# Kernel optimization log

Hardware: AMD Instinct MI355X
Metric: run time of the kernel (lower is better)

The kernel has to match this reference:

```python
"""One inference step (prompt group + sample group, shared weights) of a hybrid decoder layer.

Layer (sandwich-normed, parallel-branch Griffin-style merge):
  h = RMSNorm_pre(x); P = h @ w_in  (single combined input projection, columns split into
      [S5 input u (SSM_WIDTH) | conv h (CONV_WIDTH) | conv gate B | conv gate C | gate_A (D) | gate_B (D)])
  branch A: S5 diagonal complex SSM over groups of 16 channels (64-dim complex state per group,
      ZOH discretisation, associative scan), y = Re(C s) + D u, GELU, GLU to D_MODEL
  branch B: short gated conv  y = W_conv_out( B * conv3( C * h ) )  (causal depthwise width 3)
  m = sigmoid(gate_A) * yA + sigmoid(gate_B) * yB ; x = x + RMSNorm_post(m @ w_o)
  x = x + RMSNorm_post_ffn( SwiGLU( RMSNorm_pre_ffn(x) ) )
16 learned meta tokens are prepended to prompt sequences and dropped from y_prompt.

Inputs:  x_prompt (BATCH, SEQ, D_MODEL), x_sample (DEC_BATCH, DEC_SEQ, D_MODEL),
  state_ssm_re / state_ssm_im (DEPTH, DEC_BATCH, SSM_GROUPS, SSM_STATE),
  state_conv (DEPTH, DEC_BATCH, CONV_K-1, CONV_WIDTH), then weights (leading DEPTH axis).
Output tuple:
  y_prompt (BATCH, SEQ, D_MODEL), y_sample (DEC_BATCH, DEC_SEQ, D_MODEL),
  prompt_ssm_re, prompt_ssm_im (DEPTH, BATCH, SSM_GROUPS, SSM_STATE), prompt_conv (DEPTH, BATCH, CONV_K-1, CONV_WIDTH),
  sample_ssm_re, sample_ssm_im (DEPTH, DEC_BATCH, SSM_GROUPS, SSM_STATE), sample_conv (DEPTH, DEC_BATCH, CONV_K-1, CONV_WIDTH)
"""
import math
import jax, jax.numpy as jnp
from jax import lax

D_MODEL = 4096
BATCH = 4
SEQ = 2048
DEPTH = 1
DEC_BATCH = 128
DEC_SEQ = 8

N_META = 16
SSM_WIDTH = D_MODEL // 2
SSM_GROUP = 16
SSM_GROUPS = SSM_WIDTH // SSM_GROUP
SSM_STATE = 64
CONV_WIDTH = D_MODEL // 2
CONV_K = 3
D_FF = ((8 * D_MODEL + 3 * 256 - 1) // (3 * 256)) * 256
IN_COLS = SSM_WIDTH + 3 * CONV_WIDTH + 2 * D_MODEL
DT_MIN = 0.001
DT_MAX = 0.1
EPS = 1e-6


def rmsnorm(x, g):
    x32 = x.astype(jnp.float32)
    y = x32 * lax.rsqrt(jnp.mean(x32 * x32, axis=-1, keepdims=True) + EPS)
    return (y * g.astype(jnp.float32)).astype(x.dtype)


def _scan_op(left, right):
    a1, b1 = left
    a2, b2 = right
    return a1 * a2, a2 * b1 + b2


def s5_mixer(u, s0_re, s0_im, lam_re, lam_im, log_dt, b_re, b_im, c_re, c_im, d_skip):
    f32 = jnp.float32
    n, l, _ = u.shape
    u32 = u.astype(f32).reshape(n, l, SSM_GROUPS, SSM_GROUP)
    lam = lax.complex(lam_re.astype(f32), lam_im.astype(f32))
    dt = jnp.exp(log_dt.astype(f32))[:, None]
    lam_bar = jnp.exp(lam * dt)
    b_bar = ((lam_bar - 1.0) / lam)[:, :, None] * lax.complex(b_re.astype(f32), b_im.astype(f32))
    bu = jnp.einsum('nlgh,gph->nlgp', u32.astype(jnp.complex64), b_bar)
    s0 = lax.complex(s0_re.astype(f32), s0_im.astype(f32))
    bu = bu.at[:, 0].add(lam_bar * s0)
    a = jnp.broadcast_to(lam_bar, bu.shape)
    _, s = lax.associative_scan(_scan_op, (a, bu), axis=1)
    c = lax.complex(c_re.astype(f32), c_im.astype(f32))
    y = jnp.real(jnp.einsum('nlgp,ghp->nlgh', s, c)) + d_skip.astype(f32).reshape(SSM_GROUPS, SSM_GROUP) * u32
    s_last = s[:, -1]
    return y.reshape(n, l, SSM_WIDTH), jnp.real(s_last), jnp.imag(s_last)


def short_conv_mixer(h, gate_b, gate_c, conv_state, conv_w):
    l = h.shape[1]
    z = gate_c * h
    zp = jnp.concatenate([conv_state.astype(z.dtype), z], axis=1)
    y = conv_w[0] * zp[:, 0:l]
    for k in range(1, CONV_K):
        y = y + conv_w[k] * zp[:, k:k + l]
    return gate_b * y, zp[:, -(CONV_K - 1):]


def trunk_layer(x, s_re, s_im, conv_state, g_pre_mix, w_in, lam_re, lam_im, log_dt, b_re, b_im,
                c_re, c_im, ssm_d, w_glu_v, w_glu_g, conv_w, w_conv_out, w_o, g_post_mix,
                g_pre_ffn, w_ffn_gate, w_ffn_up, w_ffn_down, g_post_ffn):
    hn = rmsnorm(x, g_pre_mix)
    proj = hn @ w_in
    o1 = SSM_WIDTH
    o2 = o1 + CONV_WIDTH
    o3 = o2 + CONV_WIDTH
    o4 = o3 + CONV_WIDTH
    o5 = o4 + D_MODEL
    u = proj[..., :o1]
    ch = proj[..., o1:o2]
    cb = proj[..., o2:o3]
    cc = proj[..., o3:o4]
    ga = proj[..., o4:o5]
    gb = proj[..., o5:]
    y_ssm, ns_re, ns_im = s5_mixer(u, s_re, s_im, lam_re, lam_im, log_dt, b_re, b_im, c_re, c_im, ssm_d)
    y_ssm = jax.nn.gelu(y_ssm).astype(x.dtype)
    y_a = (y_ssm @ w_glu_v) * jax.nn.sigmoid(y_ssm @ w_glu_g)
    y_conv, n_conv = short_conv_mixer(ch, cb, cc, conv_state, conv_w)
    y_b = y_conv @ w_conv_out
    merged = jax.nn.sigmoid(ga) * y_a + jax.nn.sigmoid(gb) * y_b
    x = x + rmsnorm(merged @ w_o, g_post_mix)
    hf = rmsnorm(x, g_pre_ffn)
    f = (jax.nn.silu(hf @ w_ffn_gate) * (hf @ w_ffn_up)) @ w_ffn_down
    x = x + rmsnorm(f, g_post_ffn)
    return x, ns_re, ns_im, n_conv


def setup_inputs(seed: int = 0) -> dict:
    key = jax.random.key(seed)
    ks = jax.random.split(key, 32)
    f32 = jnp.float32

    def nrm(k, shape, scale):
        return jax.random.normal(k, shape, f32) * scale

    def gain(k, shape):
        return 1.0 + 0.02 * jax.random.normal(k, shape, f32)

    n_idx = jnp.arange(SSM_STATE, dtype=f32)
    lam_im = jnp.broadcast_to(math.pi * n_idx, (DEPTH, SSM_GROUPS, SSM_STATE)) + nrm(ks[8], (DEPTH, SSM_GROUPS, SSM_STATE), 0.01)
    return {
        'x_prompt': nrm(ks[0], (BATCH, SEQ, D_MODEL), 1.0),
        'x_sample': nrm(ks[1], (DEC_BATCH, DEC_SEQ, D_MODEL), 1.0),
        'state_ssm_re': nrm(ks[2], (DEPTH, DEC_BATCH, SSM_GROUPS, SSM_STATE), 0.1),
        'state_ssm_im': nrm(ks[3], (DEPTH, DEC_BATCH, SSM_GROUPS, SSM_STATE), 0.1),
        'state_conv': nrm(ks[4], (DEPTH, DEC_BATCH, CONV_K - 1, CONV_WIDTH), 1.0),
        'meta_tokens': nrm(ks[5], (N_META, D_MODEL), 1.0),
        'g_pre_mix': gain(ks[6], (DEPTH, D_MODEL)),
        'w_in': nrm(ks[7], (DEPTH, D_MODEL, IN_COLS), D_MODEL ** -0.5),
        'ssm_lambda_re': -0.5 + nrm(ks[9], (DEPTH, SSM_GROUPS, SSM_STATE), 0.01),
        'ssm_lambda_im': lam_im,
        'ssm_log_dt': jax.random.uniform(ks[10], (DEPTH, SSM_GROUPS), f32, math.log(DT_MIN), math.log(DT_MAX)),
        'ssm_b_re': nrm(ks[11], (DEPTH, SSM_GROUPS, SSM_STATE, SSM_GROUP), (2 * SSM_GROUP) ** -0.5),
        'ssm_b_im': nrm(ks[12], (DEPTH, SSM_GROUPS, SSM_STATE, SSM_GROUP), (2 * SSM_GROUP) ** -0.5),
        'ssm_c_re': nrm(ks[13], (DEPTH, SSM_GROUPS, SSM_GROUP, SSM_STATE), (2 * SSM_STATE) ** -0.5),
        'ssm_c_im': nrm(ks[14], (DEPTH, SSM_GROUPS, SSM_GROUP, SSM_STATE), (2 * SSM_STATE) ** -0.5),
        'ssm_d': nrm(ks[15], (DEPTH, SSM_WIDTH), 1.0),
        'w_glu_v': nrm(ks[16], (DEPTH, SSM_WIDTH, D_MODEL), SSM_WIDTH ** -0.5),
        'w_glu_g': nrm(ks[17], (DEPTH, SSM_WIDTH, D_MODEL), SSM_WIDTH ** -0.5),
        'conv_w': nrm(ks[18], (DEPTH, CONV_K, CONV_WIDTH), CONV_K ** -0.5),
        'w_conv_out': nrm(ks[19], (DEPTH, CONV_WIDTH, D_MODEL), CONV_WIDTH ** -0.5),
        'w_o': nrm(ks[20], (DEPTH, D_MODEL, D_MODEL), D_MODEL ** -0.5),
        'g_post_mix': gain(ks[21], (DEPTH, D_MODEL)),
        'g_pre_ffn': gain(ks[22], (DEPTH, D_MODEL)),
        'w_ffn_gate': nrm(ks[23], (DEPTH, D_MODEL, D_FF), D_MODEL ** -0.5),
        'w_ffn_up': nrm(ks[24], (DEPTH, D_MODEL, D_FF), D_MODEL ** -0.5),
        'w_ffn_down': nrm(ks[25], (DEPTH, D_FF, D_MODEL), D_FF ** -0.5),
        'g_post_ffn': gain(ks[26], (DEPTH, D_MODEL)),
    }


def reference(x_prompt, x_sample, state_ssm_re, state_ssm_im, state_conv, meta_tokens, g_pre_mix, w_in,
              ssm_lambda_re, ssm_lambda_im, ssm_log_dt, ssm_b_re, ssm_b_im, ssm_c_re, ssm_c_im, ssm_d,
              w_glu_v, w_glu_g, conv_w, w_conv_out, w_o, g_post_mix, g_pre_ffn, w_ffn_gate, w_ffn_up,
              w_ffn_down, g_post_ffn):
    nb = x_prompt.shape[0]
    meta = jnp.broadcast_to(meta_tokens.astype(x_prompt.dtype)[None], (nb, N_META, D_MODEL))
    xp = jnp.concatenate([meta, x_prompt], axis=1)
    xs = x_sample
    zero_s = jnp.zeros((nb, SSM_GROUPS, SSM_STATE), jnp.float32)
    zero_c = jnp.zeros((nb, CONV_K - 1, CONV_WIDTH), xp.dtype)
    p_re, p_im, p_cv, s_re, s_im, s_cv = [], [], [], [], [], []
    for i in range(DEPTH):
        lw = (g_pre_mix[i], w_in[i], ssm_lambda_re[i], ssm_lambda_im[i], ssm_log_dt[i], ssm_b_re[i],
              ssm_b_im[i], ssm_c_re[i], ssm_c_im[i], ssm_d[i], w_glu_v[i], w_glu_g[i], conv_w[i],
              w_conv_out[i], w_o[i], g_post_mix[i], g_pre_ffn[i], w_ffn_gate[i], w_ffn_up[i],
              w_ffn_down[i], g_post_ffn[i])
        xp, a_re, a_im, a_cv = trunk_layer(xp, zero_s, zero_s, zero_c, *lw)
        xs, b_re, b_im, b_cv = trunk_layer(xs, state_ssm_re[i], state_ssm_im[i], state_conv[i], *lw)
        p_re.append(a_re)
        p_im.append(a_im)
        p_cv.append(a_cv)
        s_re.append(b_re)
        s_im.append(b_im)
        s_cv.append(b_cv)
    y_prompt = xp[:, N_META:]
    return (y_prompt, xs, jnp.stack(p_re), jnp.stack(p_im), jnp.stack(p_cv),
            jnp.stack(s_re), jnp.stack(s_im), jnp.stack(s_cv))
```

## Files before the change

kernel.hip:

```cpp
#include <hip/hip_runtime.h>
#include <cstdio>
#include <cstdint>
#define MK_N_LAUNCHES 1
namespace pg8 {
#define PG8_LAS __attribute__((address_space(3)))
typedef unsigned short bf16_t;
typedef short bf16x8 __attribute__((ext_vector_type(8)));
typedef float f32x4 __attribute__((ext_vector_type(4)));
typedef unsigned u32x4 __attribute__((ext_vector_type(4)));
constexpr int BM = 256, BK = 64, HALF = 128, HTB = HALF * BK * 2  , STAGE_BYTES = 8 * HTB, NXCD = 8, WGM = 8;

__host__ __device__ __forceinline__ int lds_byte(int r, int c) { const int st = (r >> 4) * 2 + (c >> 5), rr = r & 15, cc = c & 31, ob = rr * 64 + cc * 2; return st * 1024 + (ob ^ (((ob >> 9) & 1) << 5)); }
__host__ __device__ __forceinline__ void stage_rc(int b, int& R, int& C) { const int st = b / 1024, sb = b % 1024, swz = sb ^ (((sb >> 9) & 1) << 5); R = (st >> 1) * 16 + swz / 64; C = (st & 1) * 32 + (swz % 64) / 2; }
__host__ __device__ __forceinline__ int perm32(int rho) { const int n = rho >> 4, i = rho & 15; return 8 * (i >> 2) + 4 * n + (i & 3); }

struct Unit { int pm, pn, kt0, nkt, part; };
struct Gemm { const bf16_t* A; const bf16_t* Bt; int M, N, K; };

__device__ __forceinline__ long long pack_unit(int pm, int pn, int part, int kt0, int nkt) { return (long long)(unsigned)(pm | (pn << 8) | (part << 16) | (kt0 << 20)) | ((long long)nkt << 32); }
__device__ __forceinline__ Unit unpack_unit(long long d) { const unsigned lo = (unsigned)d; Unit u; u.pm = lo & 255; u.pn = (lo >> 8) & 255; u.part = (lo >> 16) & 15; u.kt0 = lo >> 20; u.nkt = (int)(d >> 32); return u; }
template <int M_, int N_, int K_> struct StaticOrderT {
    static constexpr int nM = M_ / BM, nN = N_ / BM, nwg = nM * nN, nktf = K_ / BK;
    int G, c;
    __device__ __forceinline__ void init(int G_, int c_) { G = G_; c = c_; }
    __device__ __forceinline__ long long next(int i) const { const int L = i * G + c; return L >= nwg ? -1ll : map(L); }
    __device__ __forceinline__ int max_units() const { return (nwg + G - 1) / G; }
    __device__ __forceinline__ static long long map(int L) {
        int wgid = L; { constexpr int q = nwg / NXCD, r = nwg % NXCD; const int xcd = wgid % NXCD, off = wgid / NXCD; wgid = (xcd < r ? xcd * (q + 1) : r * (q + 1) + (xcd - r) * q) + off; }
        constexpr int nig = WGM * nN; const int gid = wgid / nig, fm = gid * WGM, gsz = (nM - fm) < WGM ? (nM - fm) : WGM;
        return pack_unit(fm + ((wgid % nig) % gsz), (wgid % nig) / gsz, 0, 0, nktf);
    }
};
template <int MW_, int M_, int N_, int K_, int SPLIT> struct TailSplitOrderT {
    typedef StaticOrderT<MW_, N_, K_> WO;
    static constexpr int nMw = MW_ / BM, nN = N_ / BM, nTail = (M_ - MW_) / BM * nN, np = K_ / BK / 2, base = np / SPLIT, rem = np % SPLIT;
    WO W; int nwhole;
    __device__ __forceinline__ void init(int G_, int c_) { W.init(G_, c_); nwhole = c_ < WO::nwg ? (WO::nwg - c_ + G_ - 1) / G_ : 0; }
    __device__ __forceinline__ long long next(int i) const {
        if (i < nwhole) return W.next(i);
        if (i != nwhole || W.c >= nTail * SPLIT) return -1ll;
        const int part = W.c % SPLIT, tu = W.c / SPLIT;
        return pack_unit(nMw + tu / nN, tu % nN, part, 2 * (part * base + (part < rem ? part : rem)), 2 * (base + (part < rem ? 1 : 0)));
    }
    __device__ __forceinline__ int max_units() const { return W.max_units() + 1; }
};
template <int M_, int N_, int K_, int SPLIT, int GRID> struct RoundsTailOrderT {
    typedef StaticOrderT<M_, N_, K_> WO;
    static constexpr int R = WO::nwg / GRID, nTail = WO::nwg % GRID, nkp = K_ / BK / SPLIT;
    static_assert(nTail * SPLIT <= GRID && nkp % 2 == 0 && nkp >= 2 && nkp * SPLIT * BK == K_, "RoundsTailOrderT geometry");
    int c;
    __device__ __forceinline__ void init(int c_) { c = c_; }
    __device__ __forceinline__ long long next(int i) const {
        if (i < R) return WO::map(i * GRID + c);
        if (i != R || c >= nTail * SPLIT) return -1ll;
        const Unit u = unpack_unit(WO::map(R * GRID + c / SPLIT)); const int part = c % SPLIT;
        return pack_unit(u.pm, u.pn, 1 + part, part * nkp, nkp);
    }
    __device__ __forceinline__ int max_units() const { return R + (nTail ? 1 : 0); }
};
__device__ __forceinline__ unsigned cvt_pk_bf16(float lo, float hi) { unsigned r; asm volatile("v_cvt_pk_bf16_f32 %0, %1, %2" : "=v"(r) : "v"(lo), "v"(hi)); return r; }
typedef float f32x2 __attribute__((ext_vector_type(2)));
struct NoHook { __device__ __forceinline__ void operator()() const {} };
typedef int i32x4 __attribute__((ext_vector_type(4)));
template <bool I8> __device__ __forceinline__ f32x4 mma1(bf16x8 b, bf16x8 a, f32x4 c) {
    if constexpr (I8) return __builtin_bit_cast(f32x4, __builtin_amdgcn_mfma_i32_16x16x64_i8(__builtin_bit_cast(i32x4, b), __builtin_bit_cast(i32x4, a), __builtin_bit_cast(i32x4, c), 0, 0, 0));
    else return __builtin_amdgcn_mfma_f32_16x16x32_bf16(b, a, c, 0, 0, 0);
}
template <class Epi, class Sched, bool ALIGN_EPI = false, bool SP2 = false, class Hook = NoHook, bool I8 = false>
__device__ __forceinline__ void gemm_phase(PG8_LAS unsigned char* lds, const Gemm g, const Sched& S, const Epi& E, const Hook& hook = Hook()) {
    const int tid = threadIdx.x, wid = __builtin_amdgcn_readfirstlane(tid >> 6), lane = tid & 63, wr = wid >> 2, wc = wid & 3, fr = lane & 15, fq = lane >> 4;
    const int K = g.K;
    unsigned voffA[2], voffB[2];
#pragma unroll
    for (int i = 0; i < 2; ++i) { int R, C; stage_rc(tid * 16 + i * 8192, R, C); const int Rb = Epi::PERM ? ((R & ~31) + perm32(R & 31)) : R;
        voffA[i] = (unsigned)(R * K + C) * 2u; voffB[i] = (unsigned)(Rb * K + C) * 2u; }
    const size_t kstep = (size_t)(BK * 2);
    const size_t hstep = (size_t)HALF * K * 2;
    const size_t tstep = 2 * hstep;
    const unsigned ldsw = (unsigned)wid * 1024u;
    const int aoff = lds_byte(wr * 64 + fr, fq * 8), boff = lds_byte(wc * 32 + fr, fq * 8);
#define PG8_SA(b, h) (((b) * 2 + (h)) * HTB)
#define PG8_SB(b, h) ((4 + (b) * 2 + (h)) * HTB)
#define PG8_STAGE(bufoff, gbase, voff) do { _Pragma("unroll") for (int _i = 0; _i < 2; ++_i) \
        __builtin_amdgcn_global_load_lds((const unsigned*)((const char*)(gbase) + (voff)[_i]), (PG8_LAS unsigned*)(lds + (bufoff) + ldsw + _i * 8192), 16, 0, 0); } while (0)
#define PG8_LDA(dst, b, h) do { _Pragma("unroll") for (int m = 0; m < 4; ++m) _Pragma("unroll") for (int k = 0; k < 2; ++k) dst[m][k] = *(const PG8_LAS bf16x8*)(lds + PG8_SA(b, h) + aoff + m * 2048 + k * 1024); } while (0)
#define PG8_LDB(dst, b, h) do { _Pragma("unroll") for (int n = 0; n < 2; ++n) _Pragma("unroll") for (int k = 0; k < 2; ++k) dst[n][k] = *(const PG8_LAS bf16x8*)(lds + PG8_SB(b, h) + boff + n * 2048 + k * 1024); } while (0)
#define PG8_MMA(ai, bj, At, Bt) do { __builtin_amdgcn_s_setprio(1); _Pragma("unroll") for (int k = 0; k < 2; ++k) _Pragma("unroll") for (int m = 0; m < 4; ++m) _Pragma("unroll") for (int n = 0; n < 2; ++n) \
        acc[ai][bj][m][n] = mma1<I8>(Bt[n][k], At[m][k], acc[ai][bj][m][n]); __builtin_amdgcn_s_setprio(0); } while (0)
#define PG8_WAIT_V(n) asm volatile("s_waitcnt vmcnt(" #n ")" ::: "memory")
#define PG8_WAIT_L(n) asm volatile("s_waitcnt lgkmcnt(" #n ")" ::: "memory")
#define PG8_BAR __builtin_amdgcn_s_barrier()
#define PG8_SCHED __builtin_amdgcn_sched_barrier(0)
    int ui = 0, c_pm, c_pn, c_kt0, c_nkt, c_part;
    int nhook = S.max_units() - 1;
    { const long long d0 = S.next(0); if (d0 < 0) { for (; nhook > 0; --nhook) hook(); return; } const Unit u0 = unpack_unit(d0); c_pm = u0.pm; c_pn = u0.pn; c_kt0 = u0.kt0; c_nkt = u0.nkt; c_part = u0.part; }
    f32x4 acc[2][2][4][2];
#pragma unroll
    for (int a = 0; a < 2; ++a)
#pragma unroll
        for (int b = 0; b < 2; ++b)
#pragma unroll
            for (int m = 0; m < 4; ++m)
#pragma unroll
                for (int n = 0; n < 2; ++n) acc[a][b][m][n] = (f32x4){0.f, 0.f, 0.f, 0.f};
    bf16x8 At[4][2], B0[2][2], B1[2][2];
    const char* cA = (const char*)g.A + (size_t)c_pm * tstep + (size_t)c_kt0 * kstep; const char* cB = (const char*)g.Bt + (size_t)c_pn * tstep + (size_t)c_kt0 * kstep;
    if constexpr (SP2) {
        PG8_STAGE(PG8_SB(0, 0), cB, voffB); PG8_STAGE(PG8_SB(0, 1), cB + hstep, voffB); PG8_STAGE(PG8_SA(0, 0), cA, voffA); PG8_STAGE(PG8_SA(0, 1), cA + hstep, voffA);
        if (wr == 1) PG8_BAR;
        PG8_WAIT_V(2); PG8_BAR;
        PG8_STAGE(PG8_SB(1, 0), cB + kstep, voffB); PG8_STAGE(PG8_SA(1, 0), cA + kstep, voffA); PG8_STAGE(PG8_SB(1, 1), cB + hstep + kstep, voffB);
        PG8_WAIT_V(6); PG8_BAR;
    } else {
        PG8_STAGE(PG8_SB(0, 0), cB, voffB); PG8_STAGE(PG8_SA(0, 0), cA, voffA); PG8_STAGE(PG8_SB(0, 1), cB + hstep, voffB); PG8_STAGE(PG8_SA(0, 1), cA + hstep, voffA);
        if (wr == 1) PG8_BAR;
        PG8_WAIT_V(4); PG8_BAR;
        PG8_STAGE(PG8_SB(1, 0), cB + kstep, voffB); PG8_STAGE(PG8_SA(1, 0), cA + kstep, voffA); PG8_STAGE(PG8_SB(1, 1), cB + hstep + kstep, voffB);
        PG8_WAIT_V(6); PG8_BAR;
    }
    for (;;) {
        bool has_next; const char* nA; const char* nB;
        { const long long dn = S.next(ui + 1); has_next = dn >= 0; const Unit nxt = unpack_unit(dn);
          nA = has_next ? (const char*)g.A + (size_t)nxt.pm * tstep + (size_t)nxt.kt0 * kstep : cA; nB = has_next ? (const char*)g.Bt + (size_t)nxt.pn * tstep + (size_t)nxt.kt0 * kstep : cB; }
        const int nt = c_nkt;
        for (int t = 0; t < nt; t += 2) {
            const bool last = (t == nt - 2);
            const char* a1 = cA + (size_t)(t + 1) * kstep;
            const char* a2 = last ? nA : cA + (size_t)(t + 2) * kstep; const char* b2 = last ? nB : cB + (size_t)(t + 2) * kstep;
            const char* a3 = a2 + kstep; const char* b3 = b2 + kstep;
            if constexpr (SP2) {
            PG8_LDB(B0, 0, 0); PG8_LDB(B1, 0, 1); PG8_SCHED; PG8_LDA(At, 0, 0); PG8_STAGE(PG8_SA(1, 1), a1 + hstep, voffA);
            PG8_WAIT_V(8); PG8_WAIT_L(0); PG8_BAR; PG8_MMA(0, 0, At, B0); PG8_MMA(0, 1, At, B1); PG8_BAR; PG8_SCHED;
            PG8_LDA(At, 0, 1); PG8_STAGE(PG8_SB(0, 0), b2, voffB); PG8_STAGE(PG8_SB(0, 1), b2 + hstep, voffB); PG8_STAGE(PG8_SA(0, 0), a2, voffA);
            PG8_WAIT_V(8); PG8_WAIT_L(0); PG8_BAR; PG8_MMA(1, 0, At, B0); PG8_MMA(1, 1, At, B1); PG8_BAR; PG8_SCHED;
            PG8_LDB(B0, 1, 0); PG8_LDB(B1, 1, 1); PG8_SCHED; PG8_LDA(At, 1, 0); PG8_STAGE(PG8_SA(0, 1), a2 + hstep, voffA);
            PG8_WAIT_V(8); PG8_WAIT_L(0); PG8_BAR; PG8_MMA(0, 0, At, B0); PG8_MMA(0, 1, At, B1); PG8_BAR; PG8_SCHED;
            PG8_LDA(At, 1, 1); PG8_STAGE(PG8_SB(1, 0), b3, voffB); PG8_STAGE(PG8_SB(1, 1), b3 + hstep, voffB); PG8_STAGE(PG8_SA(1, 0), a3, voffA);
            PG8_WAIT_V(8); PG8_WAIT_L(0); PG8_BAR; PG8_MMA(1, 0, At, B0); PG8_MMA(1, 1, At, B1); PG8_BAR; PG8_SCHED;
            } else {
            PG8_LDB(B0, 0, 0); PG8_SCHED; PG8_LDA(At, 0, 0); PG8_STAGE(PG8_SA(1, 1), a1 + hstep, voffA);
            PG8_WAIT_L(8); PG8_BAR; PG8_WAIT_L(0); PG8_MMA(0, 0, At, B0); PG8_BAR; PG8_SCHED;
            PG8_LDB(B1, 0, 1); PG8_STAGE(PG8_SB(0, 0), b2, voffB);
            PG8_BAR; PG8_WAIT_L(0); PG8_MMA(0, 1, At, B1); PG8_BAR;
            PG8_LDA(At, 0, 1); PG8_STAGE(PG8_SA(0, 0), a2, voffA);
            PG8_BAR; PG8_WAIT_L(0); PG8_MMA(1, 0, At, B0); PG8_BAR; PG8_SCHED;
            PG8_STAGE(PG8_SB(0, 1), b2 + hstep, voffB);
            PG8_WAIT_V(6); PG8_BAR; PG8_MMA(1, 1, At, B1); PG8_BAR;
            PG8_LDB(B0, 1, 0); PG8_SCHED; PG8_LDA(At, 1, 0); PG8_STAGE(PG8_SA(0, 1), a2 + hstep, voffA);
            PG8_WAIT_L(8); PG8_BAR; PG8_WAIT_L(0); PG8_MMA(0, 0, At, B0); PG8_BAR; PG8_SCHED;
            PG8_LDB(B1, 1, 1); PG8_STAGE(PG8_SB(1, 0), b3, voffB);
            PG8_BAR; PG8_WAIT_L(0); PG8_MMA(0, 1, At, B1); PG8_BAR;
            PG8_LDA(At, 1, 1); PG8_STAGE(PG8_SA(1, 0), a3, voffA);
            PG8_BAR; PG8_WAIT_L(0); PG8_MMA(1, 0, At, B0); PG8_BAR; PG8_SCHED;
            PG8_STAGE(PG8_SB(1, 1), b3 + hstep, voffB);
            PG8_WAIT_V(6); PG8_BAR; PG8_MMA(1, 1, At, B1); PG8_BAR;
            }
        }
        if constexpr (ALIGN_EPI) { if (wr == 0) PG8_BAR; }
        if constexpr (I8) {
#pragma unroll
            for (int a = 0; a < 2; ++a)
#pragma unroll
                for (int bq = 0; bq < 2; ++bq)
#pragma unroll
                    for (int m = 0; m < 4; ++m)
#pragma unroll
                        for (int n = 0; n < 2; ++n) acc[a][bq][m][n] = __builtin_convertvector(__builtin_bit_cast(i32x4, acc[a][bq][m][n]), f32x4); }
        if constexpr (!Epi::AFTER_DRAIN) { const Unit cu{c_pm, c_pn, c_kt0, c_nkt, c_part}; E(acc, cu, wr, wc, fr, fq); }
        if (!has_next) break;
        hook(); --nhook;
#pragma unroll
        for (int a = 0; a < 2; ++a)
#pragma unroll
            for (int b = 0; b < 2; ++b)
#pragma unroll
                for (int m = 0; m < 4; ++m)
#pragma unroll
                    for (int n = 0; n < 2; ++n) acc[a][b][m][n] = (f32x4){0.f, 0.f, 0.f, 0.f};
        ++ui; { int uj = ui; asm volatile("" : "+s"(uj)); const Unit u1 = unpack_unit(S.next(uj)); c_pm = u1.pm; c_pn = u1.pn; c_kt0 = u1.kt0; c_nkt = u1.nkt; c_part = u1.part; } cA = nA; cB = nB;
        if constexpr (ALIGN_EPI) { if (wr == 1) PG8_BAR; }
    }
    PG8_WAIT_V(0);
    if constexpr (!ALIGN_EPI) { if (wr == 0) PG8_BAR; }
    PG8_BAR;
    for (; nhook > 0; --nhook) hook();
    if constexpr (Epi::AFTER_DRAIN) { const Unit cu{c_pm, c_pn, c_kt0, c_nkt, c_part}; E.fused(acc, cu, wr, wc, fr, fq, lds, wid, lane); }
#undef PG8_SA
#undef PG8_SB
#undef PG8_STAGE
#undef PG8_LDA
#undef PG8_LDB
#undef PG8_MMA
#undef PG8_WAIT_V
#undef PG8_WAIT_L
#undef PG8_BAR
#undef PG8_SCHED
}
}
namespace pg8 {
typedef unsigned u32x2 __attribute__((ext_vector_type(2)));
__device__ __forceinline__ float bf_lo(unsigned w) { return __uint_as_float(w << 16); }
__device__ __forceinline__ float bf_hi(unsigned w) { return __uint_as_float(w & 0xffff0000u); }
__device__ __forceinline__ float sigm(float x) { return __builtin_amdgcn_rcpf(1.0f + __builtin_amdgcn_exp2f(-1.44269504089f * x)); }
__device__ __forceinline__ f32x4 sigm4(f32x4 v) { return (f32x4){sigm(v[0]), sigm(v[1]), sigm(v[2]), sigm(v[3])}; }
__device__ __forceinline__ u32x4 pack8(f32x4 v0, f32x4 v1) { u32x4 w; w.x = cvt_pk_bf16(v0[0], v0[1]); w.y = cvt_pk_bf16(v0[2], v0[3]); w.z = cvt_pk_bf16(v1[0], v1[1]); w.w = cvt_pk_bf16(v1[2], v1[3]); return w; }
__device__ __forceinline__ void unpack8(u32x4 w, f32x4& v0, f32x4& v1) { v0 = (f32x4){bf_lo(w.x), bf_hi(w.x), bf_lo(w.y), bf_hi(w.y)}; v1 = (f32x4){bf_lo(w.z), bf_hi(w.z), bf_lo(w.w), bf_hi(w.w)}; }

__device__ __forceinline__ unsigned pack4u(f32x4 v) { unsigned w = 0u;
    w = __builtin_amdgcn_cvt_pk_u8_f32(__builtin_rintf(v[0] * 255.0f), 0, w); w = __builtin_amdgcn_cvt_pk_u8_f32(__builtin_rintf(v[1] * 255.0f), 1, w);
    w = __builtin_amdgcn_cvt_pk_u8_f32(__builtin_rintf(v[2] * 255.0f), 2, w); w = __builtin_amdgcn_cvt_pk_u8_f32(__builtin_rintf(v[3] * 255.0f), 3, w); return w; }
__device__ __forceinline__ u32x2 pack8u(f32x4 v0, f32x4 v1) { u32x2 w; w.x = pack4u(v0); w.y = pack4u(v1); return w; }
__device__ __forceinline__ f32x4 unpack4u(unsigned w) { return (f32x4){(float)(w & 255u), (float)((w >> 8) & 255u), (float)((w >> 16) & 255u), (float)(w >> 24)} * (1.0f / 255.0f); }
__device__ __forceinline__ void unpack8u(u32x2 w, f32x4& v0, f32x4& v1) { v0 = unpack4u(w.x); v1 = unpack4u(w.y); }

#ifndef PG8_WT
#define PG8_WT 0
#endif
struct OutBuf { __amdgpu_buffer_rsrc_t r;
    __device__ __forceinline__ OutBuf(const void* base, size_t bytes) : r(__builtin_amdgcn_make_buffer_rsrc((void*)base, (short)0, (int)bytes, 0x00020000)) {}
    __device__ __forceinline__ void st(unsigned voff, unsigned soff, u32x4 v) const { __builtin_amdgcn_raw_buffer_store_b128(v, r, (int)(voff + soff), 0, PG8_WT); }
    __device__ __forceinline__ u32x4 ld(unsigned voff) const { return __builtin_amdgcn_raw_buffer_load_b128(r, (int)voff, 0, 0); }
    __device__ __forceinline__ void st8(unsigned voff, u32x2 v) const { __builtin_amdgcn_raw_buffer_store_b64(v, r, (int)voff, 0, PG8_WT); }
    __device__ __forceinline__ u32x2 ld8(unsigned voff) const { return __builtin_amdgcn_raw_buffer_load_b64(r, (int)voff, 0, 0); }
    __device__ __forceinline__ void stf(unsigned voff, unsigned soff, f32x4 v) const { __builtin_amdgcn_raw_buffer_store_b128(__builtin_bit_cast(u32x4, v), r, (int)(voff + soff), 0, PG8_WT); } };
struct EpiProj {
    static constexpr bool PERM = true, AFTER_DRAIN = false;
    bf16_t *U, *Z, *CB, *SGA, *SGB;
    __device__ __forceinline__ void operator()(const f32x4 (&acc)[2][2][4][2], const Unit& u, int wr, int wc, int fr, int fq) const {
        const int row0 = u.pm * BM + wr * 64 + fr, cw = wc * 32 + 8 * fq, pn = u.pn;
        if (pn >= 8 && pn < 24) {
            const OutBuf ob(Z, (size_t)9216 * 2048 * 2); const unsigned v0 = (unsigned)(row0 * 2048 + (pn - 8) * 128 + cw) * 2u;
#pragma unroll
            for (int ai = 0; ai < 2; ++ai)
#pragma unroll
                for (int m = 0; m < 4; ++m) ob.st(v0, (unsigned)(ai * HALF + m * 16) * 2048u * 2u, pack8(acc[ai][0][m][0] * acc[ai][1][m][0], acc[ai][0][m][1] * acc[ai][1][m][1]));
        } else {
            bf16_t* base; int ldc, cb; bool sg;
            if (pn < 8) { base = U; cb = pn * 256; ldc = 2048; sg = false; }
            else if (pn < 32) { base = CB; cb = (pn - 24) * 256; ldc = 2048; sg = false; }
            else if (pn < 48) { base = SGA; cb = (pn - 32) * 256; ldc = 4096; sg = true; }
            else { base = SGB; cb = (pn - 48) * 256; ldc = 4096; sg = true; }
            const OutBuf ob(base, (size_t)9216 * ldc * 2); const unsigned v0 = (unsigned)(row0 * ldc + cb + cw) * 2u;
#pragma unroll
            for (int ai = 0; ai < 2; ++ai)
#pragma unroll
                for (int m = 0; m < 4; ++m)
#pragma unroll
                    for (int bj = 0; bj < 2; ++bj) { f32x4 v0f = acc[ai][bj][m][0], v1f = acc[ai][bj][m][1];
                        if (sg) { v0f = sigm4(v0f); v1f = sigm4(v1f); }
                        ob.st(v0, (unsigned)((ai * HALF + m * 16) * ldc + bj * HALF) * 2u, pack8(v0f, v1f)); }
        }
    }
};
struct EpiGlu {
    static constexpr bool PERM = true, AFTER_DRAIN = false;
    const bf16_t* SGA; bf16_t* M1;
    __device__ __forceinline__ void operator()(const f32x4 (&acc)[2][2][4][2], const Unit& u, int wr, int wc, int fr, int fq) const {
        const int row0 = u.pm * BM + wr * 64 + fr, col = u.pn * 128 + wc * 32 + 8 * fq; const OutBuf ob(M1, (size_t)9216 * 4096 * 2), ib(SGA, (size_t)9216 * 4096);
#pragma unroll
        for (int ai = 0; ai < 2; ++ai)
#pragma unroll
            for (int m = 0; m < 4; ++m) { const unsigned off = (unsigned)((row0 + ai * HALF + m * 16) * 4096 + col);
                f32x4 s0, s1; unpack8u(ib.ld8(off), s0, s1);
                const f32x4 o0 = s0 * acc[ai][0][m][0] * sigm4(acc[ai][1][m][0]), o1 = s1 * acc[ai][0][m][1] * sigm4(acc[ai][1][m][1]);
                ob.st((unsigned)off * 2u, 0u, pack8(o0, o1)); }
    }
};
struct EpiConvOut {
    static constexpr bool PERM = true, AFTER_DRAIN = false;
    const bf16_t *SGB, *M1; bf16_t* MG; bf16_t* XT; int MW, MT;
    __device__ __forceinline__ void operator()(const f32x4 (&acc)[2][2][4][2], const Unit& u, int wr, int wc, int fr, int fq) const {
        const int row0 = u.pm * BM + wr * 64 + fr, col = u.pn * BM + wc * 32 + 8 * fq; const OutBuf ob(MG, (size_t)9216 * 4096 * 2), ig(SGB, (size_t)9216 * 4096), im(M1, (size_t)9216 * 4096 * 2);
        if (row0 >= MW) {
            const OutBuf xb(XT, (size_t)4 * MT * 4096 * 2); const unsigned v0 = (unsigned)((u.part * MT + (row0 - MW)) * 4096 + col) * 2u;
#pragma unroll
            for (int ai = 0; ai < 2; ++ai)
#pragma unroll
                for (int m = 0; m < 4; ++m)
#pragma unroll
                    for (int bj = 0; bj < 2; ++bj) xb.st(v0, (unsigned)((ai * HALF + m * 16) * 4096 + bj * HALF) * 2u, pack8(acc[ai][bj][m][0], acc[ai][bj][m][1]));
            return;
        }
#pragma unroll
        for (int ai = 0; ai < 2; ++ai)
#pragma unroll
            for (int m = 0; m < 4; ++m)
#pragma unroll
                for (int bj = 0; bj < 2; ++bj) { const unsigned off = (unsigned)((row0 + ai * HALF + m * 16) * 4096 + col + bj * HALF);
                    f32x4 s0, s1, a0, a1; unpack8u(ig.ld8(off), s0, s1); unpack8(im.ld(off * 2u), a0, a1);
                    ob.st((unsigned)off * 2u, 0u, pack8(a0 + s0 * acc[ai][bj][m][0], a1 + s1 * acc[ai][bj][m][1])); }
    }
};
struct EpiBf16Parts {
    static constexpr bool PERM = true, AFTER_DRAIN = false;
    bf16_t* C; bf16_t* XT; int MW, MT;
    __device__ __forceinline__ void operator()(const f32x4 (&acc)[2][2][4][2], const Unit& u, int wr, int wc, int fr, int fq) const {
        const int row0 = u.pm * BM + wr * 64 + fr, col = u.pn * BM + wc * 32 + 8 * fq;
        if (row0 < MW) {
            const OutBuf ob(C, (size_t)9216 * 4096 * 2); const unsigned v0 = (unsigned)(row0 * 4096 + col) * 2u;
#pragma unroll
            for (int ai = 0; ai < 2; ++ai)
#pragma unroll
                for (int m = 0; m < 4; ++m)
#pragma unroll
                    for (int bj = 0; bj < 2; ++bj) ob.st(v0, (unsigned)((ai * HALF + m * 16) * 4096 + bj * HALF) * 2u, pack8(acc[ai][bj][m][0], acc[ai][bj][m][1]));
        } else {
            const OutBuf ob(XT, (size_t)4 * MT * 4096 * 2); const unsigned v0 = (unsigned)((u.part * MT + (row0 - MW)) * 4096 + col) * 2u;
#pragma unroll
            for (int ai = 0; ai < 2; ++ai)
#pragma unroll
                for (int m = 0; m < 4; ++m)
#pragma unroll
                    for (int bj = 0; bj < 2; ++bj) ob.st(v0, (unsigned)((ai * HALF + m * 16) * 4096 + bj * HALF) * 2u, pack8(acc[ai][bj][m][0], acc[ai][bj][m][1]));
        }
    }
};
struct EpiSwiGlu {
    static constexpr bool PERM = true, AFTER_DRAIN = false;
    bf16_t* H; f32x4* XS;
    __device__ __forceinline__ void operator()(const f32x4 (&acc)[2][2][4][2], const Unit& u, int wr, int wc, int fr, int fq) const {
        if (u.part != 0) {
            const OutBuf ob(XS, (size_t)192 * 16 * 512 * 16); const unsigned v0 = ((unsigned)blockIdx.x * 16u * 512u + threadIdx.x) * 16u;
#pragma unroll
            for (int ai = 0; ai < 2; ++ai)
#pragma unroll
                for (int bj = 0; bj < 2; ++bj)
#pragma unroll
                    for (int m = 0; m < 4; ++m) ob.st(v0, (unsigned)(((ai * 2 + bj) * 4 + m) * 8192), pack8(acc[ai][bj][m][0], acc[ai][bj][m][1]));
            return;
        }
        const int row0 = u.pm * BM + wr * 64 + fr, col = u.pn * 128 + wc * 32 + 8 * fq;
        const OutBuf ob(H, (size_t)9216 * 11008 * 2); const unsigned v0 = (unsigned)(row0 * 11008 + col) * 2u;
#pragma unroll
        for (int ai = 0; ai < 2; ++ai)
#pragma unroll
            for (int m = 0; m < 4; ++m) { const f32x4 g0 = acc[ai][0][m][0], g1 = acc[ai][0][m][1];
                ob.st(v0, (unsigned)((ai * HALF + m * 16) * 11008) * 2u, pack8(g0 * sigm4(g0) * acc[ai][1][m][0], g1 * sigm4(g1) * acc[ai][1][m][1])); }
    }
};
struct EpiGateI8 {
    static constexpr bool PERM = true, AFTER_DRAIN = false;
    bf16_t *SGA, *SGB; const float* SA; const float* SB;
    __device__ __forceinline__ void operator()(const f32x4 (&acc)[2][2][4][2], const Unit& u, int wr, int wc, int fr, int fq) const {
        const int row0 = u.pm * BM + wr * 64 + fr, cw = wc * 32 + 8 * fq, cq = u.pn * BM + cw;
        const OutBuf ob(u.pn < 16 ? SGA : SGB, (size_t)9216 * 4096); const unsigned v0 = (unsigned)(row0 * 4096 + (u.pn & 15) * 256 + cw);
        f32x4 sb[2][2];
#pragma unroll
        for (int bj = 0; bj < 2; ++bj) { sb[bj][0] = *(const f32x4*)(SB + cq + bj * HALF); sb[bj][1] = *(const f32x4*)(SB + cq + bj * HALF + 4); }
#pragma unroll
        for (int ai = 0; ai < 2; ++ai)
#pragma unroll
            for (int m = 0; m < 4; ++m) { const float sa = SA[row0 + ai * HALF + m * 16];
#pragma unroll
                for (int bj = 0; bj < 2; ++bj)
                    ob.st8(v0 + (unsigned)((ai * HALF + m * 16) * 4096 + bj * HALF), pack8u(sigm4(acc[ai][bj][m][0] * (sb[bj][0] * sa)), sigm4(acc[ai][bj][m][1] * (sb[bj][1] * sa)))); }
    }
};
struct EpiSwiGluI8 {
    static constexpr bool PERM = true, AFTER_DRAIN = false;
    bf16_t* H; f32x4* XS; const float* SA; const float* SB;
    __device__ __forceinline__ void operator()(const f32x4 (&acc)[2][2][4][2], const Unit& u, int wr, int wc, int fr, int fq) const {
        if (u.part != 0) {
            const OutBuf ob(XS, (size_t)192 * 16 * 512 * 16); const unsigned v0 = ((unsigned)blockIdx.x * 16u * 512u + threadIdx.x) * 16u;
#pragma unroll
            for (int ai = 0; ai < 2; ++ai)
#pragma unroll
                for (int bj = 0; bj < 2; ++bj)
#pragma unroll
                    for (int m = 0; m < 4; ++m) ob.st(v0, (unsigned)(((ai * 2 + bj) * 4 + m) * 8192), pack8(acc[ai][bj][m][0], acc[ai][bj][m][1]));
            return;
        }
        const int row0 = u.pm * BM + wr * 64 + fr, col = u.pn * 128 + wc * 32 + 8 * fq, cq = u.pn * BM + wc * 32 + 8 * fq;
        const f32x4 sg0 = *(const f32x4*)(SB + cq), sg1 = *(const f32x4*)(SB + cq + 4), su0 = *(const f32x4*)(SB + cq + HALF), su1 = *(const f32x4*)(SB + cq + HALF + 4);
        const OutBuf ob(H, (size_t)9216 * 11008 * 2); const unsigned v0 = (unsigned)(row0 * 11008 + col) * 2u;
#pragma unroll
        for (int ai = 0; ai < 2; ++ai)
#pragma unroll
            for (int m = 0; m < 4; ++m) { const float sa = SA[row0 + ai * HALF + m * 16];
                const f32x4 g0 = acc[ai][0][m][0] * (sg0 * sa), g1 = acc[ai][0][m][1] * (sg1 * sa);
                ob.st(v0, (unsigned)((ai * HALF + m * 16) * 11008) * 2u, pack8(g0 * sigm4(g0) * (acc[ai][1][m][0] * (su0 * sa)), g1 * sigm4(g1) * (acc[ai][1][m][1] * (su1 * sa)))); }
    }
};
}
constexpr int NWAVES = 8;
constexpr int DM = 4096, NBATCH = 4, SEQ = 2048, NMETA = 16, DBATCH = 128, DSEQ = 8;
constexpr int MP = NBATCH * SEQ, MSMP = DBATCH * DSEQ, M = MP + MSMP;
constexpr int SSMW = 2048, NG = 128, GS = 16, NST = 64, CONVW = 2048, DFF = 11008, INCOLS = 16384;
constexpr int NMETACOLS = 6144;
constexpr float EPS = 1e-6f;
#ifndef MK_N_LAUNCHES
#define MK_N_LAUNCHES 1
#endif
constexpr int N_PHASES = 12;
#ifndef MK_NCONV
#define MK_NCONV 0
#endif
#ifndef MK_P7_TAIL
#define MK_P7_TAIL 1
#endif
constexpr int NCONV = MK_NCONV;
constexpr int N_LAUNCHES = MK_N_LAUNCHES;

constexpr size_t OUT_Y = 0, OUT_PRE = (size_t)M * DM, OUT_PIM = OUT_PRE + NBATCH * NG * NST, OUT_PCV = OUT_PIM + NBATCH * NG * NST,
                 OUT_SRE = OUT_PCV + NBATCH * 2 * CONVW, OUT_SIM = OUT_SRE + (size_t)DBATCH * NG * NST, OUT_SCV = OUT_SIM + (size_t)DBATCH * NG * NST,
                 OUT_END = OUT_SCV + (size_t)DBATCH * 2 * CONVW;

constexpr size_t MiB = 1u << 20;
constexpr size_t WS_CTL = 0, CTL_ZERO_BYTES = 64 * 1024;
constexpr size_t WS_LB = 1 * MiB;
constexpr size_t WS_BB = WS_LB + 256 * 1024;
constexpr size_t WS_PM = WS_BB + 1 * MiB;
constexpr size_t WS_HNM = WS_PM + 384 * 1024;
constexpr size_t WS_SMETA = WS_HNM + 128 * 1024;
constexpr size_t WS_SS1 = 3 * MiB;
constexpr size_t WS_SS2 = WS_SS1 + (size_t)M * 64 * 4;
constexpr size_t WS_WIN = 8 * MiB;
constexpr size_t WS_WGLU = WS_WIN + (size_t)INCOLS * DM * 2;
constexpr size_t WS_WCO = WS_WGLU + (size_t)2 * DM * SSMW * 2;
constexpr size_t WS_WO = WS_WCO + (size_t)DM * CONVW * 2;
constexpr size_t WS_WUP = WS_WO + (size_t)DM * DM * 2;
constexpr size_t WS_WDN = WS_WUP + (size_t)2 * DFF * DM * 2;
constexpr size_t WS_ACT = WS_WDN + (size_t)DM * DFF * 2;
constexpr size_t A36 = (size_t)M * 2048 * 2, A72 = 2 * A36;
constexpr size_t WS_R0 = WS_ACT;
constexpr size_t WS_R1 = WS_R0 + A72;
constexpr size_t WS_R2 = WS_R1 + A72;
constexpr size_t WS_R3 = WS_R2 + A36;
constexpr size_t WS_R4 = WS_R3 + A72;
constexpr size_t WS_R5 = WS_R4 + A72;
constexpr size_t WS_R6 = WS_R5 + A72;
constexpr size_t WS_END = WS_R6 + 2 * A72;
constexpr size_t WS_FR = WS_R6;
constexpr int NFRAG = 84;
constexpr size_t WS_H = WS_R1;
static_assert(WS_SS2 + (size_t)M * 64 * 4 <= WS_WIN && WS_SMETA + 64 * 1024 <= WS_SS1, "small region");
static_assert(WS_H + (size_t)M * DFF * 2 <= WS_R5, "H overlay");
static_assert(WS_END <= 1024 * MiB, "workspace budget");
constexpr int CW_BAR = 1024;
static_assert((CW_BAR + 5504) * 4 <= (int)CTL_ZERO_BYTES, "barrier words inside the memset region");

constexpr int RING_OFF = 0, RING_BYTES = 131072;
constexpr int SSM_WB = 32 * 528;
constexpr int TOT_OFF = 8 * SSM_WB;
constexpr int MISC_OFF = 147456 - 256;
static_assert(TOT_OFF + 8192 <= MISC_OFF && RING_BYTES <= MISC_OFF, "LDS map");
constexpr int LDS_BYTES = 147456;

#define GAS __attribute__((address_space(1)))
#define LAS __attribute__((address_space(3)))
typedef unsigned short bf16;
typedef unsigned v4u __attribute__((ext_vector_type(4)));
typedef unsigned v2u __attribute__((ext_vector_type(2)));
typedef float f32x4 __attribute__((ext_vector_type(4)));
typedef short bf16x8 __attribute__((ext_vector_type(8)));
#define LDS_WAIT() asm volatile("s_waitcnt lgkmcnt(0)" ::: "memory")
#define VM_WAIT() asm volatile("s_waitcnt vmcnt(0)" ::: "memory")
__device__ __forceinline__ unsigned f2bf(float f) { unsigned u = __builtin_bit_cast(unsigned, f); return (u + 0x7fffu + ((u >> 16) & 1u)) >> 16; }
__device__ __forceinline__ unsigned pk2(float lo, float hi) { return f2bf(lo) | (f2bf(hi) << 16); }
__device__ __forceinline__ float bflo(unsigned w) { return __uint_as_float(w << 16); }
__device__ __forceinline__ float bfhi(unsigned w) { return __uint_as_float(w & 0xffff0000u); }
__device__ __forceinline__ float bf1(bf16 b) { return __uint_as_float(((unsigned)b) << 16); }
#define XB_TMO      128
#define XB_XCNT(j)  (256  + 64 * (j))
#define XB_XSUB(j)  (1280 + 64 * (j))
#define XB_XGEN(j)  (2304 + 64 * (j))
#define XB_TOP      3328
#define XB_TOPGEN   3392
#define XCD_BAR_WORDS 3456
#define XB_LSUB(j)  (3456 + 64 * (j))
#define XB_LGEN(j)  (4480 + 64 * (j))
#define XCD_ALL_WORDS 5504
#define XB_SPIN_CAP (1u << 18)

__device__ __forceinline__ unsigned xb_ld(unsigned* p)              { return __hip_atomic_load(p, __ATOMIC_RELAXED, __HIP_MEMORY_SCOPE_AGENT); }
__device__ __forceinline__ unsigned xb_add(unsigned* p, unsigned v) { return __hip_atomic_fetch_add(p, v, __ATOMIC_RELAXED, __HIP_MEMORY_SCOPE_AGENT); }
__device__ __forceinline__ unsigned xb_xcc_id() { return (unsigned)__builtin_amdgcn_s_getreg((3 << 11) | 20) & 0xFu; }
#define XB_SPIN(cond, bar) do { unsigned _sp = 0; while (cond) { __builtin_amdgcn_s_sleep(1); \
    if ((++_sp & 255u) == 0u) { if (xb_ld(&(bar)[XB_TMO])) break; if (_sp > XB_SPIN_CAP) { atomicAdd(&(bar)[XB_TMO], 1u); break; } } } } while (0)

struct XcdBarrier {
    unsigned* bar; unsigned x;
    volatile LAS unsigned* st;
};

__device__ __forceinline__ XcdBarrier xcd_barrier_post(unsigned* bar, volatile LAS unsigned* st) {
    XcdBarrier b; b.bar = bar; b.x = xb_xcc_id(); b.st = st;
    if (threadIdx.x == 0) (void)xb_add(&bar[XB_XCNT(b.x)], 1u);
    return b;
}
__device__ __forceinline__ void xcd_barrier_complete(unsigned* bar, unsigned x, unsigned& nloc, unsigned& nx) {
    const unsigned G = gridDim.x * gridDim.y * gridDim.z;
    unsigned sum, cnt, mine, sp = 0u;
    for (;;) {
        sum = 0u; cnt = 0u; mine = 0u;
#pragma unroll
        for (unsigned j = 0; j < 16; ++j) { const unsigned c = xb_ld(&bar[XB_XCNT(j)]); sum += c; cnt += (c > 0u) ? 1u : 0u; mine = (j == x) ? c : mine; }
        if (sum == G) break;
        __builtin_amdgcn_s_sleep(1);
        if ((++sp & 255u) == 0u) { if (xb_ld(&bar[XB_TMO])) break; if (sp > XB_SPIN_CAP) { atomicAdd(&bar[XB_TMO], 1u); break; } }
    }
    nloc = mine > 0u ? mine : 1u; nx = cnt > 0u ? cnt : 1u;
}

__device__ __forceinline__ void xcd_barrier(const XcdBarrier& b) {
    asm volatile("s_waitcnt vmcnt(0)" ::: "memory");
    __syncthreads();
    if (threadIdx.x == 0) {
        unsigned* bar = b.bar;
        __builtin_amdgcn_s_waitcnt(0);
        unsigned nloc = b.st[0], nx = b.st[1];
        if (nloc == 0u) { xcd_barrier_complete(bar, b.x, nloc, nx); b.st[0] = nloc; b.st[1] = nx; }
        const unsigned old = xb_add(&bar[XB_XSUB(b.x)], 1u);
        const unsigned gen = old / nloc;
        if (old + 1u == (gen + 1u) * nloc) {
            __builtin_amdgcn_fence(__ATOMIC_RELEASE, "agent");
            asm volatile("s_waitcnt vmcnt(0)" ::: "memory");
            const unsigned og = xb_add(&bar[XB_TOP], 1u);
            const unsigned tg = og / nx;
            if (og + 1u == (tg + 1u) * nx) xb_add(&bar[XB_TOPGEN], 1u);
            else XB_SPIN(xb_ld(&bar[XB_TOPGEN]) == tg, bar);
            __builtin_amdgcn_fence(__ATOMIC_ACQUIRE, "agent");
            xb_add(&bar[XB_XGEN(b.x)], 1u);
            asm volatile("s_waitcnt vmcnt(0)" ::: "memory");
        } else {
            XB_SPIN(xb_ld(&bar[XB_XGEN(b.x)]) == gen, bar);
            __builtin_amdgcn_fence(__ATOMIC_ACQUIRE, "agent");
            asm volatile("s_waitcnt vmcnt(0)" ::: "memory");
        }
    }
    __syncthreads();
}
__device__ __forceinline__ void xcd_local_sync(const XcdBarrier& b) {
    asm volatile("" ::: "memory"); __builtin_amdgcn_s_barrier(); asm volatile("" ::: "memory");
    if (threadIdx.x == 0) {
        unsigned* bar = b.bar; unsigned nloc = b.st[0], nx = b.st[1];
        if (nloc == 0u) { xcd_barrier_complete(bar, b.x, nloc, nx); b.st[0] = nloc; b.st[1] = nx; }
        const unsigned old = xb_add(&bar[XB_LSUB(b.x)], 1u), gen = old / nloc;
        if (old + 1u == (gen + 1u) * nloc) xb_add(&bar[XB_LGEN(b.x)], 1u);
        else XB_SPIN(xb_ld(&bar[XB_LGEN(b.x)]) == gen, bar);
    }
    asm volatile("" ::: "memory"); __builtin_amdgcn_s_barrier(); asm volatile("" ::: "memory");
}
struct XcdSyncHook { XcdBarrier b; __device__ __forceinline__ void operator()() const { xcd_local_sync(b); } };
__device__ __forceinline__ float wave_sum(float v) {
#pragma unroll
    for (int o = 1; o < 64; o <<= 1) v += __shfl_xor(v, o);
    return v;
}
__device__ __forceinline__ float gelu_tanh(float x) {
    const float y = 0.7978845608028654f * (x + 0.044715f * x * x * x);
    const float e = __builtin_amdgcn_exp2f(2.885390081777927f * y);
    const float th = 1.0f - 2.0f * __builtin_amdgcn_rcpf(e + 1.0f);
    return 0.5f * x * (1.0f + th);
}
#ifndef MK_NT_COPY
#define MK_NT_COPY 1
#endif
#ifndef MK_WDROP
#define MK_WDROP 0
#endif
__device__ __forceinline__ unsigned f2bfw(float f) { unsigned u = __builtin_bit_cast(unsigned, f); const int sh = 16 + MK_WDROP; return ((u + ((1u << (sh - 1)) - 1u) + ((u >> sh) & 1u)) >> sh) << MK_WDROP; }
__device__ __forceinline__ unsigned pk2w(float lo, float hi) { return MK_WDROP ? (f2bfw(lo) | (f2bfw(hi) << 16)) : pk2(lo, hi); }
template <bool NT = false> __device__ __forceinline__ void p0_transpose_item(const float* W, int Nsrc, int c0, bf16* WT, int K, int r0, int k0, LAS unsigned* scr, int lane) {
    const float* src = W + (size_t)k0 * Nsrc + c0 + lane;
    float v[64];
#pragma unroll
    for (int i = 0; i < 64; ++i) v[i] = __builtin_nontemporal_load(src + (size_t)i * Nsrc);
#pragma unroll
    for (int i = 0; i < 32; ++i) scr[i * 66 + lane] = pk2w(v[2 * i], v[2 * i + 1]);
    LDS_WAIT(); asm volatile("" ::: "memory");
    const int c = lane & 7;
#pragma unroll
    for (int j = 0; j < 8; ++j) { const int n = (lane >> 3) + 8 * j; const LAS unsigned* s = scr + (4 * c) * 66 + n;
        v4u o; o.x = s[0]; o.y = s[66]; o.z = s[132]; o.w = s[198];
        GAS v4u* d = (GAS v4u*)(WT + (size_t)(r0 + n) * K + k0 + 8 * c); if (NT) __builtin_nontemporal_store(o, d); else *d = o; }
    LDS_WAIT(); asm volatile("" ::: "memory");
}
#define TL_LOAD(v, t) do { _Pragma("unroll") for (int i = 0; i < 16; ++i) v[i] = __builtin_nontemporal_load(src + (size_t)((t) * 64 + i) * (size_t)(Nsrc >> 2)); __builtin_amdgcn_sched_barrier(0); } while (0)
#define TL_EMIT(v, t) do { _Pragma("unroll") for (int e = 0; e < 4; ++e) { v4u o0, o1; \
        o0.x = pk2w(v[0][e], v[1][e]); o0.y = pk2w(v[2][e], v[3][e]); o0.z = pk2w(v[4][e], v[5][e]); o0.w = pk2w(v[6][e], v[7][e]); \
        o1.x = pk2w(v[8][e], v[9][e]); o1.y = pk2w(v[10][e], v[11][e]); o1.z = pk2w(v[12][e], v[13][e]); o1.w = pk2w(v[14][e], v[15][e]); \
        LAS v4u* w_ = (LAS v4u*)(scr + (4 * q + e) * 144 + 32 * h); w_[0] = o0; w_[1] = o1; } \
        LDS_WAIT(); asm volatile("" ::: "memory"); \
        _Pragma("unroll") for (int j = 0; j < 8; ++j) { const int n = (lane >> 3) + 8 * j; const v4u o = *(const LAS v4u*)(scr + n * 144 + 16 * (lane & 7)); \
            GAS v4u* d = (GAS v4u*)(WT + (size_t)(r0 + n) * K + k0 + (t) * 64 + 8 * (lane & 7)); if (NTS) __builtin_nontemporal_store(o, d); else *d = o; } \
        LDS_WAIT(); asm volatile("" ::: "memory"); } while (0)
template <int NT, bool NTS> __device__ __forceinline__ void tr_lds(const float* W, int Nsrc, int c0, bf16* WT, int K, int r0, int k0, LAS unsigned char* scr, int lane) {
    const int q = lane & 15, h = lane >> 4;
    const GAS f32x4* src = (const GAS f32x4*)(W + (size_t)(k0 + 16 * h) * Nsrc + c0 + 4 * q);
    f32x4 va[16], vb[16]; TL_LOAD(va, 0);
#pragma unroll
    for (int t = 0; t < NT; t += 2) { if (t + 1 < NT) TL_LOAD(vb, t + 1); TL_EMIT(va, t); if (t + 1 < NT) { if (t + 2 < NT) TL_LOAD(va, t + 2); TL_EMIT(vb, t + 1); } }
}
#undef TL_LOAD
#undef TL_EMIT
__device__ __forceinline__ unsigned q8pack(f32x4 v) {
    unsigned w = 0u;
    w = __builtin_amdgcn_cvt_pk_u8_f32(__builtin_rintf(v.x + 128.0f), 0, w); w = __builtin_amdgcn_cvt_pk_u8_f32(__builtin_rintf(v.y + 128.0f), 1, w);
    w = __builtin_amdgcn_cvt_pk_u8_f32(__builtin_rintf(v.z + 128.0f), 2, w); w = __builtin_amdgcn_cvt_pk_u8_f32(__builtin_rintf(v.w + 128.0f), 3, w);
    return w ^ 0x80808080u;
}
__device__ __forceinline__ void rms_row_to_bf16(const float* xrow, const float* g, bf16* orow, signed char* q8row, float* q8scale, int lane) {
    const GAS f32x4* xr = (const GAS f32x4*)xrow + lane; const GAS f32x4* gr = (const GAS f32x4*)g + lane;
    f32x4 v[16]; float s = 0.f;
#pragma unroll
    for (int j = 0; j < 16; ++j) { v[j] = xr[64 * j]; s += (v[j].x * v[j].x + v[j].y * v[j].y) + (v[j].z * v[j].z + v[j].w * v[j].w); }
    const float rstd = 1.0f / sqrtf(wave_sum(s) * (1.0f / DM) + EPS);
    GAS v2u* o8 = (GAS v2u*)orow + lane; float amax = 0.f;
#pragma unroll
    for (int j = 0; j < 16; ++j) { const f32x4 gv = gr[64 * j]; v[j] = v[j] * rstd * gv; v2u o; o.x = pk2(v[j].x, v[j].y); o.y = pk2(v[j].z, v[j].w); o8[64 * j] = o;
        amax = fmaxf(amax, fmaxf(fmaxf(fabsf(v[j].x), fabsf(v[j].y)), fmaxf(fabsf(v[j].z), fabsf(v[j].w)))); }
    if (q8row) {
#pragma unroll
        for (int o = 1; o < 64; o <<= 1) amax = fmaxf(amax, __shfl_xor(amax, o));
        const float qs = amax > 0.f ? 127.0f / amax : 0.f;
        if (lane == 0) *q8scale = amax * (1.0f / 127.0f);
        GAS unsigned* q4 = (GAS unsigned*)q8row + lane;
#pragma unroll
        for (int j = 0; j < 16; ++j) q4[64 * j] = q8pack(v[j] * qs);
    }
}

__device__ __forceinline__ void q8_strip(const float* W, int Nsrc, int c0, signed char* WT8, float* SB, int r0, LAS unsigned char* lds, int wave, int lane) {
    LAS float* red = (LAS float*)(lds + 12288); LAS unsigned* scr = (LAS unsigned*)(lds + wave * 16384);
    const float* src = W + (size_t)(wave * 512) * Nsrc + c0 + lane;
    float amax = 0.f;
    for (int t = 0; t < 8; ++t) { float v[64];
#pragma unroll
        for (int i = 0; i < 64; ++i) v[i] = src[(size_t)(t * 64 + i) * Nsrc];
#pragma unroll
        for (int i = 0; i < 64; ++i) amax = fmaxf(amax, fabsf(v[i])); }
    red[wave * 64 + lane] = amax;
    __syncthreads();
    float cmax = 0.f;
#pragma unroll
    for (int w = 0; w < 8; ++w) cmax = fmaxf(cmax, red[w * 64 + lane]);
    const float qs = cmax > 0.f ? 127.0f / cmax : 0.f;
    if (wave == 0) SB[r0 + lane] = cmax * (1.0f / 127.0f);
    for (int t = 0; t < 8; ++t) { float v[64];
#pragma unroll
        for (int i = 0; i < 64; ++i) v[i] = src[(size_t)(t * 64 + i) * Nsrc];
#pragma unroll
        for (int i = 0; i < 16; ++i) scr[i * 66 + lane] = q8pack((f32x4){v[4 * i] * qs, v[4 * i + 1] * qs, v[4 * i + 2] * qs, v[4 * i + 3] * qs});
        LDS_WAIT(); asm volatile("" ::: "memory");
        const int c = lane & 3;
#pragma unroll
        for (int jj = 0; jj < 4; ++jj) { const int n = (lane >> 2) + 16 * jj; const LAS unsigned* sq = scr + (4 * c) * 66 + n;
            v4u o; o.x = sq[0]; o.y = sq[66]; o.z = sq[132]; o.w = sq[198];
            *(GAS v4u*)(WT8 + (size_t)(r0 + n) * 4096 + wave * 512 + t * 64 + 16 * c) = o; }
        LDS_WAIT(); asm volatile("" ::: "memory"); }
    __syncthreads();
}
#define TR_LOAD(v, t) do { _Pragma("unroll") for (int i = 0; i < 16; ++i) v[i] = __builtin_nontemporal_load(src + (size_t)((t) * 64 + i) * (size_t)(Nsrc >> 2)); __builtin_amdgcn_sched_barrier(0); } while (0)
#define TR_EMIT_BF(v, t) do { _Pragma("unroll") for (int e = 0; e < 4; ++e) { v4u o0, o1; \
        o0.x = pk2w(v[0][e], v[1][e]); o0.y = pk2w(v[2][e], v[3][e]); o0.z = pk2w(v[4][e], v[5][e]); o0.w = pk2w(v[6][e], v[7][e]); \
        o1.x = pk2w(v[8][e], v[9][e]); o1.y = pk2w(v[10][e], v[11][e]); o1.z = pk2w(v[12][e], v[13][e]); o1.w = pk2w(v[14][e], v[15][e]); \
        GAS v4u* d = (GAS v4u*)(dst + (size_t)e * K + (t) * 64); __builtin_nontemporal_store(o0, d); __builtin_nontemporal_store(o1, d + 1); } } while (0)
#define TR_EMIT_I8(v, t) do { _Pragma("unroll") for (int e = 0; e < 4; ++e) { const float sc = qv[e]; v4u o; \
        o.x = q8pack((f32x4){v[0][e] * sc, v[1][e] * sc, v[2][e] * sc, v[3][e] * sc}); o.y = q8pack((f32x4){v[4][e] * sc, v[5][e] * sc, v[6][e] * sc, v[7][e] * sc}); \
        o.z = q8pack((f32x4){v[8][e] * sc, v[9][e] * sc, v[10][e] * sc, v[11][e] * sc}); o.w = q8pack((f32x4){v[12][e] * sc, v[13][e] * sc, v[14][e] * sc, v[15][e] * sc}); \
        { GAS v4u* d_ = (GAS v4u*)(dst + (size_t)e * 4096 + (t) * 64); if (MK_NT_COPY) __builtin_nontemporal_store(o, d_); else *d_ = o; } } } while (0)
#define TR_PIPE(EMIT) do { f32x4 va[16], vb[16]; TR_LOAD(va, 0); \
        _Pragma("unroll") for (int t = 0; t < NT; t += 2) { if (t + 1 < NT) TR_LOAD(vb, t + 1); EMIT(va, t); if (t + 1 < NT) { if (t + 2 < NT) TR_LOAD(va, t + 2); EMIT(vb, t + 1); } } } while (0)
#define TR_PIPE3(EMIT) do { f32x4 va[16], vb[16], vc[16]; TR_LOAD(va, 0); if (1 < NT) TR_LOAD(vb, 1); \
        _Pragma("unroll") for (int t = 0; t < NT; t += 3) { if (t + 2 < NT) TR_LOAD(vc, t + 2); EMIT(va, t); \
            if (t + 1 < NT) { if (t + 3 < NT) TR_LOAD(va, t + 3); EMIT(vb, t + 1); } \
            if (t + 2 < NT) { if (t + 4 < NT) TR_LOAD(vb, t + 4); EMIT(vc, t + 2); } } } while (0)
template <int NT> __device__ __forceinline__ void tr_run(const float* W, int Nsrc, int c0, bf16* WT, int K, int r0, int k0, int lane) {
    const int q = lane & 15, h = lane >> 4;
    const GAS f32x4* src = (const GAS f32x4*)(W + (size_t)(k0 + 16 * h) * Nsrc + c0 + 4 * q);
    bf16* dst = WT + (size_t)(r0 + 4 * q) * K + k0 + 16 * h;
    TR_PIPE(TR_EMIT_BF);
}
template <int NT> __device__ __forceinline__ void q8_run(const float* W, int Nsrc, int c0, signed char* WT8, int r0, int k0, float qs, int lane) {
    const int q = lane & 15, h = lane >> 4;
    f32x4 qv; qv.x = __shfl(qs, 4 * q); qv.y = __shfl(qs, 4 * q + 1); qv.z = __shfl(qs, 4 * q + 2); qv.w = __shfl(qs, 4 * q + 3);
    const GAS f32x4* src = (const GAS f32x4*)(W + (size_t)(k0 + 16 * h) * Nsrc + c0 + 4 * q);
    signed char* dst = WT8 + (size_t)(r0 + 4 * q) * 4096 + k0 + 16 * h;
    TR_PIPE3(TR_EMIT_I8);
}
struct Args { const float* in[27]; float* out; unsigned char* ws; int ph_lo, ph_hi; };
__device__ __forceinline__ const float* in_ptr(int i) {
    const __attribute__((address_space(4))) char* ka = (const __attribute__((address_space(4))) char*)__builtin_amdgcn_kernarg_segment_ptr();
    asm volatile("" : "+s"(ka));
    return *(const float* const __attribute__((address_space(4)))*)(ka + 8 * i);
}

typedef float f32x16 __attribute__((ext_vector_type(16)));
__device__ __forceinline__ int ssm_off(int j, int q) { return j * 528 + q * 4; }
template <bool PROMPT>
__device__ __forceinline__ void ssm_tile(LAS unsigned char* wb, LAS float* tot, const bf16* U, bf16* YS, const unsigned char* FRg, const float* LB, const float* SMETA,
                                         const float* st_re, const float* st_im, float* out, int g, int bq, int rowbase, int wave, int lane) {
    const int j = lane & 31, h2 = lane >> 5;
    const __amdgpu_buffer_rsrc_t rsF = __builtin_amdgcn_make_buffer_rsrc((void*)FRg, (short)0, NFRAG * 1024, 0x00020000);
    const __amdgpu_buffer_rsrc_t rsU = __builtin_amdgcn_make_buffer_rsrc((void*)(U + (size_t)rowbase * SSMW + g * 16), (short)0, 256 * SSMW * 2, 0x00020000);
    const unsigned voffF = (unsigned)lane * 16u, voffU = (unsigned)(8 * j * SSMW + 8 * h2) * 2u;
#define SSM_LDF(f) __builtin_bit_cast(bf16x8, __builtin_amdgcn_raw_buffer_load_b128(rsF, voffF, (f) * 1024, 0))
    bf16x8 X[8], WA[16], WB[16];
#pragma unroll
    for (int ks = 0; ks < 8; ++ks) X[ks] = __builtin_bit_cast(bf16x8, __builtin_amdgcn_raw_buffer_load_b128(rsU, voffU, ks * SSMW * 2, 0));
#pragma unroll
    for (int f = 0; f < 16; ++f) WA[f] = SSM_LDF(f);
    __builtin_amdgcn_sched_barrier(0);
#pragma unroll
    for (int f = 0; f < 16; ++f) WB[f] = SSM_LDF(16 + f);
    __builtin_amdgcn_sched_barrier(0);
#pragma unroll
    for (int qb = 0; qb < 4; ++qb) { f32x16 acc = {};
#pragma unroll
        for (int ks = 0; ks < 8; ++ks) acc = __builtin_amdgcn_mfma_f32_32x32x16_bf16(qb < 2 ? WA[qb * 8 + ks] : WB[(qb - 2) * 8 + ks], X[ks], acc, 0, 0, 0);
#pragma unroll
        for (int c4 = 0; c4 < 4; ++c4) *(LAS f32x4*)(wb + ssm_off(j, 32 * qb + 8 * c4 + 4 * h2)) = (f32x4){acc[4 * c4], acc[4 * c4 + 1], acc[4 * c4 + 2], acc[4 * c4 + 3]};
        __builtin_amdgcn_sched_barrier(0); }
    bf16x8 A0[10];
#pragma unroll
    for (int f = 0; f < 2; ++f) A0[f] = SSM_LDF(32 + f);
#pragma unroll
    for (int f = 0; f < 8; ++f) A0[2 + f] = SSM_LDF(52 + f);
    __builtin_amdgcn_sched_barrier(0);
    LDS_WAIT();
    const int gp = g * 64 + lane;
    float fre[32], fim[32];
#pragma unroll
    for (int jj = 0; jj < 32; ++jj) { fre[jj] = *(LAS float*)(wb + ssm_off(jj, lane)); fim[jj] = *(LAS float*)(wb + ssm_off(jj, 64 + lane)); }
    const float a1r = LB[2 * 8192 + gp], a1i = LB[3 * 8192 + gp];
    if (PROMPT) {
        const float a32r = LB[4 * 8192 + gp], a32i = LB[5 * 8192 + gp];
        float sr = SMETA[gp], si = SMETA[8192 + gp];
        float tr = 0.f, ti = 0.f;
#pragma unroll
        for (int jj = 0; jj < 32; ++jj) { const float nr = a1r * tr - a1i * ti + fre[jj], ni = a1r * ti + a1i * tr + fim[jj]; tr = nr; ti = ni; }
        tot[wave * 128 + lane] = tr; tot[wave * 128 + 64 + lane] = ti;
        __syncthreads();
        for (int w2 = 0; w2 < wave; ++w2) { const float xr = tot[w2 * 128 + lane], xi = tot[w2 * 128 + 64 + lane]; const float nr = a32r * sr - a32i * si + xr, ni = a32r * si + a32i * sr + xi; sr = nr; si = ni; }
        if (wave == 7) { out[OUT_PRE + (size_t)(bq * NG + g) * NST + lane] = a32r * sr - a32i * si + tr; out[OUT_PIM + (size_t)(bq * NG + g) * NST + lane] = a32r * si + a32i * sr + ti; }
#pragma unroll
        for (int jj = 0; jj < 32; ++jj) { *(LAS float*)(wb + ssm_off(jj, lane)) = sr; *(LAS float*)(wb + ssm_off(jj, 64 + lane)) = si;
            const float nr = a1r * sr - a1i * si + fre[jj], ni = a1r * si + a1i * sr + fim[jj]; sr = nr; si = ni; }
    } else {
#pragma unroll
        for (int j0 = 0; j0 < 32; j0 += 8) { float s0r[8], s0i[8];
#pragma unroll
            for (int jj = 0; jj < 8; ++jj) { const size_t so = ((size_t)(bq + j0 + jj) * NG + g) * NST + lane; s0r[jj] = st_re[so]; s0i[jj] = st_im[so]; }
            __builtin_amdgcn_sched_barrier(0);
#pragma unroll
            for (int jj = 0; jj < 8; ++jj) { const size_t so = ((size_t)(bq + j0 + jj) * NG + g) * NST + lane; const float sr = s0r[jj], si = s0i[jj];
                *(LAS float*)(wb + ssm_off(j0 + jj, lane)) = sr; *(LAS float*)(wb + ssm_off(j0 + jj, 64 + lane)) = si;
                out[OUT_SRE + so] = a1r * sr - a1i * si + fre[j0 + jj]; out[OUT_SIM + so] = a1r * si + a1i * sr + fim[j0 + jj]; } }
    }
    LDS_WAIT();
    bf16x8 S[8];
#pragma unroll
    for (int ks = 0; ks < 8; ++ks) { const f32x4 v0 = *(LAS f32x4*)(wb + ssm_off(j, 16 * ks + 8 * h2)), v1 = *(LAS f32x4*)(wb + ssm_off(j, 16 * ks + 8 * h2 + 4));
        S[ks] = __builtin_bit_cast(bf16x8, pg8::pack8(v0, v1)); }
#define SSM_OUT(rb, acc) do { _Pragma("unroll") for (int c4 = 0; c4 < 4; ++c4) { const int t = 2 * (rb) + (c4 >> 1), h0 = 8 * (c4 & 1) + 4 * h2; \
        v2u o; o.x = pg8::cvt_pk_bf16(gelu_tanh(acc[4 * c4]), gelu_tanh(acc[4 * c4 + 1])); o.y = pg8::cvt_pk_bf16(gelu_tanh(acc[4 * c4 + 2]), gelu_tanh(acc[4 * c4 + 3])); \
        *(GAS v2u*)(YS + (size_t)(rowbase + 8 * j + t) * SSMW + g * 16 + h0) = o; } } while (0)
    __builtin_amdgcn_sched_barrier(0);
    { bf16x8 A1[12];
#pragma unroll
      for (int f = 0; f < 4; ++f) A1[f] = SSM_LDF(34 + f);
#pragma unroll
      for (int f = 0; f < 8; ++f) A1[4 + f] = SSM_LDF(60 + f);
      __builtin_amdgcn_sched_barrier(0);
      f32x16 acc = {};
#pragma unroll
      for (int ks = 0; ks < 2; ++ks) acc = __builtin_amdgcn_mfma_f32_32x32x16_bf16(A0[ks], X[ks], acc, 0, 0, 0);
#pragma unroll
      for (int ks = 0; ks < 8; ++ks) acc = __builtin_amdgcn_mfma_f32_32x32x16_bf16(A0[2 + ks], S[ks], acc, 0, 0, 0);
      __builtin_amdgcn_sched_barrier(0);
      bf16x8 A2[14];
#pragma unroll
      for (int f = 0; f < 6; ++f) A2[f] = SSM_LDF(38 + f);
#pragma unroll
      for (int f = 0; f < 8; ++f) A2[6 + f] = SSM_LDF(68 + f);
      __builtin_amdgcn_sched_barrier(0);
      SSM_OUT(0, acc);
      __builtin_amdgcn_sched_barrier(0);
      f32x16 acc1 = {};
#pragma unroll
      for (int ks = 0; ks < 4; ++ks) acc1 = __builtin_amdgcn_mfma_f32_32x32x16_bf16(A1[ks], X[ks], acc1, 0, 0, 0);
#pragma unroll
      for (int ks = 0; ks < 8; ++ks) acc1 = __builtin_amdgcn_mfma_f32_32x32x16_bf16(A1[4 + ks], S[ks], acc1, 0, 0, 0);
      __builtin_amdgcn_sched_barrier(0);
      bf16x8 A3[16];
#pragma unroll
      for (int f = 0; f < 8; ++f) A3[f] = SSM_LDF(44 + f);
#pragma unroll
      for (int f = 0; f < 8; ++f) A3[8 + f] = SSM_LDF(76 + f);
      __builtin_amdgcn_sched_barrier(0);
      SSM_OUT(1, acc1);
      __builtin_amdgcn_sched_barrier(0);
      f32x16 acc2 = {};
#pragma unroll
      for (int ks = 0; ks < 6; ++ks) acc2 = __builtin_amdgcn_mfma_f32_32x32x16_bf16(A2[ks], X[ks], acc2, 0, 0, 0);
#pragma unroll
      for (int ks = 0; ks < 8; ++ks) acc2 = __builtin_amdgcn_mfma_f32_32x32x16_bf16(A2[6 + ks], S[ks], acc2, 0, 0, 0);
      SSM_OUT(2, acc2);
      __builtin_amdgcn_sched_barrier(0);
      f32x16 acc3 = {};
#pragma unroll
      for (int ks = 0; ks < 8; ++ks) acc3 = __builtin_amdgcn_mfma_f32_32x32x16_bf16(A3[ks], X[ks], acc3, 0, 0, 0);
#pragma unroll
      for (int ks = 0; ks < 8; ++ks) acc3 = __builtin_amdgcn_mfma_f32_32x32x16_bf16(A3[8 + ks], S[ks], acc3, 0, 0, 0);
      SSM_OUT(3, acc3); }
#undef SSM_OUT
#undef SSM_LDF
}

__global__ void __launch_bounds__(NWAVES * 64, 2) fwd(Args args) {
    extern __shared__ __attribute__((aligned(16))) unsigned char lds_raw[];
    LAS unsigned char* lds = (LAS unsigned char*)lds_raw;
    volatile LAS unsigned* MISC = (volatile LAS unsigned*)(lds + MISC_OFF);
    const int tid = threadIdx.x, lane = tid & 63, wave = __builtin_amdgcn_readfirstlane(tid >> 6);
    const int G = gridDim.x; const int bx = blockIdx.x; const int vcu = (G % 8 == 0) ? (bx % 8) * (G / 8) + bx / 8 : bx;
    const int gw = vcu * NWAVES + wave, NGW = G * NWAVES;
    unsigned char* ws = args.ws;
    unsigned* ctl = (unsigned*)(ws + WS_CTL);
    float* out = args.out;
    float* LB = (float*)(ws + WS_LB); float* BB = (float*)(ws + WS_BB); float* PM = (float*)(ws + WS_PM); bf16* HNM = (bf16*)(ws + WS_HNM);
    float* SMETA = (float*)(ws + WS_SMETA);
    bf16* WT_IN = (bf16*)(ws + WS_WIN); bf16* WT_GLU = (bf16*)(ws + WS_WGLU); bf16* WT_CO = (bf16*)(ws + WS_WCO); bf16* WT_O = (bf16*)(ws + WS_WO); bf16* WT_UP = (bf16*)(ws + WS_WUP); bf16* WT_DN = (bf16*)(ws + WS_WDN);
    bf16* HN = (bf16*)(ws + WS_R0); bf16* YS = (bf16*)(ws + WS_R0); bf16* YC = (bf16*)(ws + WS_R0 + A36); bf16* HF = (bf16*)(ws + WS_R0);
    bf16* U = (bf16*)(ws + WS_R1); bf16* Z = (bf16*)(ws + WS_R1 + A36); bf16* M1 = (bf16*)(ws + WS_R6 + A72);
    bf16* CB = (bf16*)(ws + WS_R2); bf16* SGA = (bf16*)(ws + WS_R3); bf16* SGB = (bf16*)(ws + WS_R4); bf16* MG = (bf16*)(ws + WS_R5);
    signed char* HN8 = (signed char*)(ws + WS_R5); signed char* WT_IN8 = (signed char*)(ws + WS_WIN + (size_t)64 * MiB); float* SAH = (float*)(ws + WS_SS1 + 131072); float* SBIN = (float*)(ws + WS_SS2 + 131072); signed char* HF8 = (signed char*)(ws + WS_R0); signed char* WT_UP8 = (signed char*)(ws + WS_WUP); float* SA = (float*)(ws + WS_SS1 + 65536); float* SB = (float*)(ws + WS_SS2); float* AMX = (float*)(ws + WS_R6 + A72);       bf16* OB = (bf16*)(ws + WS_R6); bf16* FB = (bf16*)(ws + WS_R6 + A72); bf16* XT = (bf16*)(ws + WS_WIN);   float* RS1 = (float*)(ws + WS_SS1); bf16* HB = (bf16*)(ws + WS_H);

    for (int u = tid; u < 64; u += NWAVES * 64) MISC[u] = 0u;
    __syncthreads();
    XcdBarrier bar; bar.bar = ctl + CW_BAR; bar.x = 0; bar.st = nullptr;
    if (N_LAUNCHES != N_PHASES) bar = xcd_barrier_post(ctl + CW_BAR, MISC + 8);
#define GRID_BAR() do { if (N_LAUNCHES != N_PHASES) xcd_barrier(bar); } while (0)
    const int lo = args.ph_lo, hi = args.ph_hi;
#define IN(k) (lo <= (k) && (k) < hi)
#define BOTH(k) (IN(k) && IN((k) + 1))

    if (IN(0)) {
        const float* x_prompt = in_ptr(0); const float* x_sample = in_ptr(1); const float* meta = in_ptr(5); const float* g_pre_mix = in_ptr(6); const float* w_in = in_ptr(7);
        const float* lam_re = in_ptr(8); const float* lam_im = in_ptr(9); const float* log_dt = in_ptr(10); const float* b_re = in_ptr(11); const float* b_im = in_ptr(12);
        const float* c_re = in_ptr(13); const float* c_im = in_ptr(14); const float* ssm_d = in_ptr(15); const float* w_glu_v = in_ptr(16); const float* w_glu_g = in_ptr(17);
        const float* w_conv_out = in_ptr(19); const float* w_o = in_ptr(20); const float* w_ffn_gate = in_ptr(23); const float* w_ffn_up = in_ptr(24); const float* w_ffn_down = in_ptr(25);
        for (int g = bx; g < NG; g += G) {
            LAS float* LPR = (LAS float*)(lds + RING_OFF); LAS float* LPI = LPR + 9 * 64; LAS float* BR = LPI + 9 * 64; LAS float* BI = BR + 1024;
            LAS float* CR = BI + 1024; LAS float* CI = CR + 1024; LAS float* MT = CI + 1024; LAS float* DD = MT + 2048;
            { const double dt = exp((double)log_dt[g]);
              for (int e = tid; e < 10 * 64; e += NWAVES * 64) {
                const int p = e & 63, dsel = e >> 6, idx = g * 64 + p; const double dd = dsel < 9 ? (double)dsel : 256.0;
                const double a = (double)lam_re[idx] * dt * dd, b = (double)lam_im[idx] * dt * dd, ea = exp(a); const float vr = (float)(ea * cos(b)), vi = (float)(ea * sin(b));
                if (dsel < 9) { LPR[dsel * 64 + p] = vr; LPI[dsel * 64 + p] = vi; }
                if (dsel == 1) { LB[idx] = vr; LB[8192 + idx] = vi; } else if (dsel == 8) { LB[2 * 8192 + idx] = vr; LB[3 * 8192 + idx] = vi; } else if (dsel == 9) { LB[4 * 8192 + idx] = vr; LB[5 * 8192 + idx] = vi; } }
              if (tid >= 128 && tid < 192) {
                const int p = tid - 128, idx = g * 64 + p; const double lr = (double)lam_re[idx], li = (double)lam_im[idx];
                const double a = lr * dt, b = li * dt, ea = exp(a), sb = sin(b), cb = cos(b);
                const double sh = sin(0.5 * b), nr = expm1(a) * cb - 2.0 * sh * sh, ni = ea * sb;
                const double inv = 1.0 / (lr * lr + li * li), qr = (nr * lr + ni * li) * inv, qi = (ni * lr - nr * li) * inv;
                for (int h = 0; h < 16; ++h) { const double br = (double)b_re[idx * 16 + h], bi = (double)b_im[idx * 16 + h];
                    const float vr = (float)(qr * br - qi * bi), vi = (float)(qr * bi + qi * br);
                    BB[idx * 16 + h] = vr; BB[131072 + idx * 16 + h] = vi; BR[p * 16 + h] = vr; BI[p * 16 + h] = vi; } } }
            for (int i = tid; i < 1024; i += NWAVES * 64) { CR[i] = c_re[g * 1024 + i]; CI[i] = c_im[g * 1024 + i]; }
            if (tid < 16) DD[tid] = ssm_d[g * 16 + tid];
            __syncthreads();
            for (int e = tid; e < 2048; e += NWAVES * 64) { const int d = e >> 8, h = (e >> 4) & 15, hp = e & 15; float sacc = 0.f;
                for (int p = 0; p < 64; ++p) { const float cr = CR[h * 64 + p], ci = CI[h * 64 + p], lr = LPR[d * 64 + p], li = LPI[d * 64 + p];
                    const float tr = cr * lr - ci * li, ti = cr * li + ci * lr; sacc += tr * BR[p * 16 + hp] - ti * BI[p * 16 + hp]; }
                MT[e] = sacc; }
            __syncthreads();
            unsigned char* FRg = ws + WS_FR + (size_t)g * NFRAG * 1024;
            for (int pr = tid; pr < NFRAG * 64; pr += NWAVES * 64) {
                const int f = pr >> 6, l = pr & 63, row = l & 31, kb = 8 * (l >> 5); float v[8];
                if (f < 32) { const int qb = f >> 3, ks = f & 7, q = 32 * qb + row, p = q & 63;
#pragma unroll
                    for (int i = 0; i < 8; ++i) { const float lr = LPR[(7 - ks) * 64 + p], li = LPI[(7 - ks) * 64 + p], br = BR[p * 16 + kb + i], bi = BI[p * 16 + kb + i];
                        v[i] = (q < 64) ? (lr * br - li * bi) : (lr * bi + li * br); }
                } else if (f < 52) { const int ft = f - 32, rb = ft < 2 ? 0 : (ft < 6 ? 1 : (ft < 12 ? 2 : 3)), ks = ft - rb * (rb + 1), t = 2 * rb + (row >> 4), h = row & 15;
#pragma unroll
                    for (int i = 0; i < 8; ++i) { const int hp = kb + i; float x = 0.f; if (t >= ks) { x = MT[((t - ks) << 8) + (h << 4) + hp]; if (t == ks && h == hp) x += DD[h]; } v[i] = x; }
                } else { const int fg = f - 52, rb = fg >> 3, ks = fg & 7, t = 2 * rb + (row >> 4), h = row & 15;
#pragma unroll
                    for (int i = 0; i < 8; ++i) { const int q = 16 * ks + kb + i, p = q & 63; const float cr = CR[h * 64 + p], ci = CI[h * 64 + p], lr = LPR[(t + 1) * 64 + p], li = LPI[(t + 1) * 64 + p];
                        v[i] = (q < 64) ? (cr * lr - ci * li) : -(cr * li + ci * lr); }
                }
                v4u o; o.x = pk2(v[0], v[1]); o.y = pk2(v[2], v[3]); o.z = pk2(v[4], v[5]); o.w = pk2(v[6], v[7]);
                *(GAS v4u*)(FRg + (size_t)pr * 16) = o;
            }
            __syncthreads();
        }
        LAS unsigned* scr = (LAS unsigned*)(lds + RING_OFF + wave * 16384);
        if (bx >= G - NG) { const int st = bx - (G - NG);
            q8_strip(w_in, INCOLS, 8192 + 64 * st, WT_IN8, SBIN, 64 * st, lds + RING_OFF, wave, lane); }
        constexpr int I_IN = (DM / 64) * (8192 / 64);
        for (int it = gw; it < I_IN; it += NGW) {
            const int nblk = 8192 / 64, kb = it / nblk, nb = it % nblk, r0 = nb * 64; int c0;
            if (r0 < 2048) c0 = r0;
            else if (r0 < 6144) { const int q = r0 - 2048; c0 = (((q >> 7) & 1) ? 6144 : 2048) + 128 * (q >> 8) + (q & 127); }
            else if (r0 < 8192) c0 = 4096 + (r0 - 6144);
            else c0 = r0;
            p0_transpose_item(w_in, INCOLS, c0, WT_IN, DM, r0, kb * 64, scr, lane);
        }
        for (int it = gw; it < 2 * (DFF / 256) * (DM / 64); it += NGW) {
            const int kc = it / (2 * (DFF / 256)), sp = it % (2 * (DFF / 256)), sel = sp / (DFF / 256), c0 = (sp % (DFF / 256)) * 256 + 4 * lane;
            const GAS f32x4* src = (const GAS f32x4*)((sel ? w_ffn_up : w_ffn_gate) + (size_t)(kc * 64) * DFF + c0);
            f32x4 mx = (f32x4){0.f, 0.f, 0.f, 0.f};
#pragma unroll
            for (int t = 0; t < 4; ++t) { f32x4 v[16];
#pragma unroll
                for (int i = 0; i < 16; ++i) v[i] = __builtin_nontemporal_load(src + (size_t)(t * 16 + i) * (DFF / 4));
#pragma unroll
                for (int i = 0; i < 16; ++i) { mx.x = fmaxf(mx.x, fabsf(v[i].x)); mx.y = fmaxf(mx.y, fabsf(v[i].y)); mx.z = fmaxf(mx.z, fabsf(v[i].z)); mx.w = fmaxf(mx.w, fabsf(v[i].w)); } }
            *(GAS f32x4*)(AMX + (size_t)kc * (2 * DFF) + 256 * (c0 >> 7) + 128 * sel + (c0 & 127)) = mx; }
        for (int m = gw; m < M + NMETA; m += NGW) {
            const float* xr = m < MP ? x_prompt + (size_t)m * DM : (m < M ? x_sample + (size_t)(m - MP) * DM : meta + (size_t)(m - M) * DM);
            bf16* orow = m < M ? HN + (size_t)m * DM : HNM + (size_t)(m - M) * DM;
            rms_row_to_bf16(xr, g_pre_mix, orow, m < M ? HN8 + (size_t)m * DM : nullptr, SAH + (m < M ? m : 0), lane);
        }
        if (BOTH(0)) GRID_BAR();
    }

    if (IN(1)) {
      const int GG = G - NCONV;
      if (NCONV == 0 || bx >= GG) {
        const int cw0 = NCONV ? (bx - GG) * NWAVES + wave : gw, cwn = NCONV ? NCONV * NWAVES : NGW;
        const float* w_glu_v = in_ptr(16); const float* w_glu_g = in_ptr(17); const float* w_conv_out = in_ptr(19); const float* w_o = in_ptr(20);
        const float* w_ffn_gate = in_ptr(23); const float* w_ffn_up = in_ptr(24); const float* w_ffn_down = in_ptr(25);
#ifdef MK_PROBE_C2
        for (int rep = 0; rep < 2; ++rep) {
#endif
        constexpr int I_UP = (2 * DFF / 64) * (DM / 256), I_GLU = (SSMW / 256) * (2 * DM / 64), I_CO = (CONVW / 256) * (DM / 64), I_O = (DM / 256) * (DM / 64);
        constexpr int I_DN = (DFF / 128) * (DM / 64), NITEMS = I_UP + I_GLU + I_CO + I_O + I_DN;
        for (int it = cw0; it < NITEMS; it += cwn) {
            int r = it;
            if (r < I_UP) { const int ch = r / (2 * DFF / 64), st = r % (2 * DFF / 64), r0 = st * 64; float cmax = 0.f;
#pragma unroll
                for (int c = 0; c < DM / 64; ++c) cmax = fmaxf(cmax, AMX[c * (2 * DFF) + r0 + lane]);
                if (ch == 0) SB[r0 + lane] = cmax * (1.0f / 127.0f);
                q8_run<4>(((r0 >> 7) & 1) ? w_ffn_up : w_ffn_gate, DFF, 128 * (r0 >> 8) + (r0 & 127), WT_UP8, r0, ch * 256, cmax > 0.f ? 127.0f / cmax : 0.f, lane); continue; } r -= I_UP;
            if (r < I_GLU) { const int nblk = 2 * DM / 64, kb = r / nblk, nb = r % nblk, r0 = nb * 64; const int c0 = 128 * (r0 >> 8) + (r0 & 127);
                tr_lds<4, MK_NT_COPY != 0>(((r0 >> 7) & 1) ? w_glu_g : w_glu_v, DM, c0, WT_GLU, SSMW, r0, kb * 256, lds + RING_OFF + wave * 16384, lane); continue; } r -= I_GLU;
            if (r < I_CO) { const int nblk = DM / 64, kb = r / nblk, nb = r % nblk; tr_lds<4, MK_NT_COPY != 0>(w_conv_out, DM, nb * 64, WT_CO, CONVW, nb * 64, kb * 256, lds + RING_OFF + wave * 16384, lane); continue; } r -= I_CO;
            if (r < I_O) { const int nblk = DM / 64, kb = r / nblk, nb = r % nblk; tr_lds<4, MK_NT_COPY != 0>(w_o, DM, nb * 64, WT_O, DM, nb * 64, kb * 256, lds + RING_OFF + wave * 16384, lane); continue; } r -= I_O;
            { const int nblk = DM / 64, kb = r / nblk, nb = r % nblk; tr_lds<2, MK_NT_COPY != 0>(w_ffn_down, DM, nb * 64, WT_DN, DFF, nb * 64, kb * 128, lds + RING_OFF + wave * 16384, lane); }
        }
#ifdef MK_PROBE_C2
        }
#endif
      }
      if (NCONV == 0) __syncthreads();
      if (NCONV == 0 || bx < GG) {
        LAS float* red = (LAS float*)(lds + RING_OFF);
        for (int t = bx; t < NMETACOLS / 16; t += GG) {
            const int n0 = t * 16, kbase = wave * 512;
            const bf16* ap = HNM + (size_t)(lane & 15) * DM + kbase + 8 * (lane >> 4);
            const bf16* bp = WT_IN + (size_t)(n0 + (lane & 15)) * DM + kbase + 8 * (lane >> 4);
            f32x4 acc = (f32x4){0.f, 0.f, 0.f, 0.f};
#pragma unroll 4
            for (int k = 0; k < 512; k += 32) { const bf16x8 af = *(const GAS bf16x8*)(ap + k), bf = *(const GAS bf16x8*)(bp + k);
                acc = __builtin_amdgcn_mfma_f32_16x16x32_bf16(af, bf, acc, 0, 0, 0); }
#pragma unroll
            for (int r = 0; r < 4; ++r) red[(wave * 4 + r) * 64 + lane] = acc[r];
            __syncthreads();
            LAS float* pmt = red + 2048;
            if (tid < 256) { const int r = tid >> 6; float s = 0.f;
#pragma unroll
                for (int w = 0; w < 8; ++w) s += red[(w * 4 + r) * 64 + lane];
                PM[(size_t)(4 * (lane >> 4) + r) * NMETACOLS + n0 + (lane & 15)] = s; pmt[(4 * (lane >> 4) + r) * 16 + (lane & 15)] = s; }
            __syncthreads();
            if (t < NG && wave == 0) {
                const int gp = t * 64 + lane; const float lbr = LB[gp], lbi = LB[8192 + gp]; float bbr[16], bbi[16], sr = 0.f, si = 0.f;
#pragma unroll
                for (int h = 0; h < 16; ++h) { bbr[h] = BB[gp * 16 + h]; bbi[h] = BB[131072 + gp * 16 + h]; }
                for (int tau = 0; tau < NMETA; ++tau) { float br = 0.f, bi = 0.f;
#pragma unroll
                    for (int h = 0; h < 16; ++h) { const float uu = pmt[tau * 16 + h]; br = fmaf(bbr[h], uu, br); bi = fmaf(bbi[h], uu, bi); }
                    const float nr = lbr * sr - lbi * si + br, ni = lbr * si + lbi * sr + bi; sr = nr; si = ni; }
                SMETA[gp] = sr; SMETA[8192 + gp] = si;
            }
        }
        __syncthreads();
#ifdef MK_PROBE_G2
        for (int rep = 0; rep < 2; ++rep) {
#endif
        { pg8::Gemm g{(const bf16*)HN8, (const bf16*)WT_IN8, M, 8192, DM / 2}; typedef pg8::StaticOrderT<M, 8192, DM / 2> SO; SO S; S.init(GG, bx);
          pg8::EpiGateI8 E{SGA, SGB, SAH, SBIN};
          pg8::gemm_phase<pg8::EpiGateI8, SO, true, true, pg8::NoHook, true>(lds + RING_OFF, g, S, E); }
        { pg8::Gemm g{HN, WT_IN, M, 8192, DM}; typedef pg8::StaticOrderT<M, 8192, DM> SO; SO S; S.init(GG, NCONV ? bx : (bx + G / 2) % G);
          pg8::EpiProj E{U, Z, CB, SGA, SGB};
          pg8::gemm_phase<pg8::EpiProj, SO, true, true>(lds + RING_OFF, g, S, E); }
#ifdef MK_PROBE_G2
        }
#endif
      }
        if (BOTH(1)) GRID_BAR();
    }

    if (IN(2)) {
        const float* st_re = in_ptr(2); const float* st_im = in_ptr(3);
        {
            LAS unsigned char* wb = lds + RING_OFF + wave * SSM_WB; int par = 0;
            for (int it = bx; it < NBATCH * NG; it += G) {
                const int g = __builtin_amdgcn_readfirstlane(G == 256 ? 64 * ((bx >> 2) & 1) + 32 * (it >> 8) + (bx >> 3) : it >> 2), b = __builtin_amdgcn_readfirstlane(it & 3);
                ssm_tile<true>(wb, (LAS float*)(lds + TOT_OFF + par * 4096), U, YS, ws + WS_FR + (size_t)g * NFRAG * 1024, LB, SMETA, st_re, st_im, out, g, b, b * SEQ + 256 * wave, wave, lane);
                par ^= 1; }
            for (int it = bx; it < NG / 2; it += G) {
                const int g = __builtin_amdgcn_readfirstlane(2 * it + (wave >> 2)), tile = wave & 3;
                ssm_tile<false>(wb, (LAS float*)(lds + TOT_OFF), U, YS, ws + WS_FR + (size_t)g * NFRAG * 1024, LB, SMETA, st_re, st_im, out, g, 32 * tile, MP + 256 * tile, wave, lane); }
            if (bx >= NG / 2) {
                const float* st_cv = in_ptr(4); const float* conv_w = in_ptr(18);
            const int nthr = (G - NG / 2) * NWAVES * 64, t0 = ((bx - NG / 2) * NWAVES + wave) * 64 + lane;
            for (int it = t0; it < M * (CONVW / 8); it += nthr) {
                const int row = it >> 8, c = (it & 255) * 8;
                float z1[8], z2[8];
                const v4u z0w = *(const GAS v4u*)(Z + (size_t)row * CONVW + c), cbw = *(const GAS v4u*)(CB + (size_t)row * CONVW + c);
                int t; const float* sv1 = nullptr; const float* sv2 = nullptr; int m1 = -1, m2 = -1;
                if (row < MP) { t = row & (SEQ - 1); if (t < 1) m1 = 15; if (t < 2) m2 = 14 + t; }
                else { const int sI = row - MP, b = sI >> 3; t = sI & 7; if (t < 1) sv1 = st_cv + (size_t)(b * 2 + 1) * CONVW + c; if (t < 2) sv2 = st_cv + (size_t)(b * 2 + t) * CONVW + c; }
                if (t >= 1) { const v4u w = *(const GAS v4u*)(Z + (size_t)(row - 1) * CONVW + c); z1[0] = bflo(w.x); z1[1] = bfhi(w.x); z1[2] = bflo(w.y); z1[3] = bfhi(w.y); z1[4] = bflo(w.z); z1[5] = bfhi(w.z); z1[6] = bflo(w.w); z1[7] = bfhi(w.w); }
                else if (sv1) {
#pragma unroll
                    for (int e = 0; e < 8; ++e) z1[e] = sv1[e]; }
                else {
#pragma unroll
                    for (int e = 0; e < 8; ++e) { const int cc = c + e, q = 2048 + (cc >> 7) * 256 + (cc & 127); z1[e] = PM[(size_t)m1 * NMETACOLS + q] * PM[(size_t)m1 * NMETACOLS + q + 128]; } }
                if (t >= 2) { const v4u w = *(const GAS v4u*)(Z + (size_t)(row - 2) * CONVW + c); z2[0] = bflo(w.x); z2[1] = bfhi(w.x); z2[2] = bflo(w.y); z2[3] = bfhi(w.y); z2[4] = bflo(w.z); z2[5] = bfhi(w.z); z2[6] = bflo(w.w); z2[7] = bfhi(w.w); }
                else if (sv2) {
#pragma unroll
                    for (int e = 0; e < 8; ++e) z2[e] = sv2[e]; }
                else {
#pragma unroll
                    for (int e = 0; e < 8; ++e) { const int cc = c + e, q = 2048 + (cc >> 7) * 256 + (cc & 127); z2[e] = PM[(size_t)m2 * NMETACOLS + q] * PM[(size_t)m2 * NMETACOLS + q + 128]; } }
                const float z0[8] = {bflo(z0w.x), bfhi(z0w.x), bflo(z0w.y), bfhi(z0w.y), bflo(z0w.z), bfhi(z0w.z), bflo(z0w.w), bfhi(z0w.w)};
                const float cbv[8] = {bflo(cbw.x), bfhi(cbw.x), bflo(cbw.y), bfhi(cbw.y), bflo(cbw.z), bfhi(cbw.z), bflo(cbw.w), bfhi(cbw.w)};
                float y[8];
#pragma unroll
                for (int e = 0; e < 8; ++e) y[e] = cbv[e] * (conv_w[c + e] * z2[e] + conv_w[CONVW + c + e] * z1[e] + conv_w[2 * CONVW + c + e] * z0[e]);
                v4u o; o.x = pk2(y[0], y[1]); o.y = pk2(y[2], y[3]); o.z = pk2(y[4], y[5]); o.w = pk2(y[6], y[7]);
                *(GAS v4u*)(YC + (size_t)row * CONVW + c) = o;
            }
            for (int it = t0; it < (NBATCH + DBATCH) * 2 * CONVW; it += nthr) {
                const int c = it & (CONVW - 1), k = (it >> 11) & 1, sq = it >> 12;
                if (sq < NBATCH) out[OUT_PCV + (size_t)(sq * 2 + k) * CONVW + c] = bf1(Z[(size_t)(sq * SEQ + SEQ - 2 + k) * CONVW + c]);
                else { const int b = sq - NBATCH; out[OUT_SCV + (size_t)(b * 2 + k) * CONVW + c] = bf1(Z[(size_t)(MP + b * DSEQ + DSEQ - 2 + k) * CONVW + c]); }
            }
            }
        }
        if (BOTH(2)) GRID_BAR();
    }

    if (IN(3)) {
        pg8::Gemm g{YS, WT_GLU, M, 2 * DM, SSMW}; typedef pg8::StaticOrderT<M, 2 * DM, SSMW> SO; SO S; S.init(G, bx);
        pg8::EpiGlu E{SGA, M1};
        pg8::gemm_phase<pg8::EpiGlu, SO, true, true>(lds + RING_OFF, g, S, E);
        if (BOTH(3)) GRID_BAR();
    }
    if (IN(4)) {
        pg8::Gemm g{YC, WT_CO, M, DM, CONVW}; typedef pg8::TailSplitOrderT<MP, M, DM, CONVW, 4> SO; SO S; S.init(G, bx);
        pg8::EpiConvOut E{SGB, M1, MG, XT, MP, MSMP};
        pg8::gemm_phase<pg8::EpiConvOut, SO, true, true>(lds + RING_OFF, g, S, E);
        if (BOTH(4)) GRID_BAR();
    }
    if (IN(5)) {
        for (int it = gw; it < 2 * MSMP; it += NGW) {
            const int r = it >> 1, cbase = (it & 1) * 2048; const size_t ro = (size_t)(MP + r) * DM + cbase;
            const GAS v4u* xp = (const GAS v4u*)(XT + (size_t)r * DM + cbase) + lane;
            const GAS v4u* m1 = (const GAS v4u*)(M1 + ro) + lane; const GAS v2u* sg = (const GAS v2u*)((const GAS unsigned char*)SGB + ro) + lane; GAS v4u* mg = (GAS v4u*)(MG + ro) + lane;
#pragma unroll
            for (int j = 0; j < 4; ++j) { f32x4 a0, a1; pg8::unpack8(xp[64 * j], a0, a1);
#pragma unroll
                for (int p = 1; p < 4; ++p) { f32x4 c0, c1; pg8::unpack8(xp[64 * j + (size_t)p * MSMP * DM / 8], c0, c1); a0 = a0 + c0; a1 = a1 + c1; }
                f32x4 b0, b1, s0, s1; pg8::unpack8(m1[64 * j], b0, b1); { const v2u w = sg[64 * j]; pg8::u32x2 w2; w2.x = w.x; w2.y = w.y; pg8::unpack8u(w2, s0, s1); }
                mg[64 * j] = pg8::pack8(b0 + s0 * a0, b1 + s1 * a1); }
        }
        if (BOTH(5)) GRID_BAR();
    }
    if (IN(6)) {
        pg8::Gemm g{MG, WT_O, M, DM, DM}; typedef pg8::TailSplitOrderT<MP, M, DM, DM, 4> SO; SO S; S.init(G, bx);
        pg8::EpiBf16Parts E{OB, XT, MP, MSMP};
        pg8::gemm_phase<pg8::EpiBf16Parts, SO, true, true>(lds + RING_OFF, g, S, E);
        if (BOTH(6)) GRID_BAR();
    }
    if (IN(7)) {
        const float* x_prompt = in_ptr(0); const float* x_sample = in_ptr(1); const float* g_post_mix = in_ptr(21); const float* g_pre_ffn = in_ptr(22);
        for (int m = gw; m < M; m += NGW) {
            const GAS f32x4* xr = (const GAS f32x4*)(m < MP ? x_prompt + (size_t)m * DM : x_sample + (size_t)(m - MP) * DM) + 2 * lane;
            const GAS f32x4* g1 = (const GAS f32x4*)g_post_mix + 2 * lane; const GAS f32x4* g2 = (const GAS f32x4*)g_pre_ffn + 2 * lane;
            GAS v4u* ob = (GAS v4u*)(OB + (size_t)m * DM) + lane;
            f32x4 v[8][2]; float s = 0.f;
            if (m < MP) {
#pragma unroll
                for (int j = 0; j < 8; ++j) pg8::unpack8(ob[64 * j], v[j][0], v[j][1]);
            } else {
                const GAS v4u* xp = (const GAS v4u*)(XT + (size_t)(m - MP) * DM) + lane;
#pragma unroll
                for (int j = 0; j < 8; ++j) { f32x4 a0, a1; pg8::unpack8(xp[64 * j], a0, a1);
#pragma unroll
                    for (int p = 1; p < 4; ++p) { f32x4 c0, c1; pg8::unpack8(xp[64 * j + (size_t)p * MSMP * DM / 8], c0, c1); a0 = a0 + c0; a1 = a1 + c1; }
                    pg8::unpack8(pg8::pack8(a0, a1), v[j][0], v[j][1]); }
            }
#pragma unroll
            for (int j = 0; j < 8; ++j)
#pragma unroll
                for (int q = 0; q < 2; ++q) s += (v[j][q].x * v[j][q].x + v[j][q].y * v[j][q].y) + (v[j][q].z * v[j][q].z + v[j][q].w * v[j][q].w);
            const float rstd = 1.0f / sqrtf(wave_sum(s) * (1.0f / DM) + EPS);
            s = 0.f;
#pragma unroll
            for (int j = 0; j < 8; ++j)
#pragma unroll
                for (int q = 0; q < 2; ++q) { v[j][q] = xr[128 * j + q] + v[j][q] * rstd * g1[128 * j + q]; s += (v[j][q].x * v[j][q].x + v[j][q].y * v[j][q].y) + (v[j][q].z * v[j][q].z + v[j][q].w * v[j][q].w); }
            const float rstd2 = 1.0f / sqrtf(wave_sum(s) * (1.0f / DM) + EPS);
#pragma unroll
            for (int j = 0; j < 8; ++j) ob[64 * j] = pg8::pack8(v[j][0], v[j][1]);
            float amax = 0.f;
#pragma unroll
            for (int j = 0; j < 8; ++j)
#pragma unroll
                for (int q = 0; q < 2; ++q) { v[j][q] = v[j][q] * rstd2 * g2[128 * j + q];
                    amax = fmaxf(amax, fmaxf(fmaxf(fabsf(v[j][q].x), fabsf(v[j][q].y)), fmaxf(fabsf(v[j][q].z), fabsf(v[j][q].w)))); }
#pragma unroll
            for (int o = 1; o < 64; o <<= 1) amax = fmaxf(amax, __shfl_xor(amax, o));
            const float qs = amax > 0.f ? 127.0f / amax : 0.f;
            if (lane == 0) SA[m] = amax * (1.0f / 127.0f);
            GAS v2u* o8 = (GAS v2u*)(HF8 + (size_t)m * DM) + lane;
#pragma unroll
            for (int j = 0; j < 8; ++j) { v2u o;
                o.x = q8pack(v[j][0] * qs); o.y = q8pack(v[j][1] * qs); o8[64 * j] = o; }
        }
        if (BOTH(7)) GRID_BAR();
    }
    if (IN(8)) {
#if MK_P7_TAIL
        pg8::Gemm g{(const bf16*)HF8, (const bf16*)WT_UP8, M, 2 * DFF, DM / 2}; typedef pg8::RoundsTailOrderT<M, 2 * DFF, DM / 2, 8, 256> SO; SO S; S.init(bx);
        pg8::EpiSwiGluI8 E{HB, (pg8::f32x4*)(ws + WS_R5), SA, SB};
        if (G == 256) pg8::gemm_phase<pg8::EpiSwiGluI8, SO, true, true, pg8::NoHook, true>(lds + RING_OFF, g, S, E);
        if (BOTH(8)) GRID_BAR();
#else
        pg8::Gemm g{HF, WT_UP, M, 2 * DFF, DM}; typedef pg8::StaticOrderT<M, 2 * DFF, DM> SO; SO S; S.init(G, bx);
        pg8::EpiSwiGlu E{HB, (pg8::f32x4*)(ws + WS_R5)};
        pg8::gemm_phase<pg8::EpiSwiGlu, SO, true, true>(lds + RING_OFF, g, S, E);
#endif
    }
#if defined(MK_PROBE_SAMETILE)
    if (IN(9)) {
        struct SameTile { int pm, pn; __device__ __forceinline__ long long next(int i) const { return i < 12 ? pg8::pack_unit(pm, pn, 0, 0, DM / 64) : -1ll; } __device__ __forceinline__ int max_units() const { return 12; } };
        pg8::Gemm g{HF, WT_UP, M, 2 * DFF, DM}; SameTile S{MK_PROBE_SAMETILE ? (bx & 31) : 0, MK_PROBE_SAMETILE ? (bx >> 5) : 0}; pg8::EpiSwiGlu E{HB, (pg8::f32x4*)(ws + WS_R5)};
        pg8::gemm_phase<pg8::EpiSwiGlu, SameTile, true, true>(lds + RING_OFF, g, S, E);
        GRID_BAR();
    }
#endif
    if (IN(9)) {
#if MK_P7_TAIL
        typedef pg8::RoundsTailOrderT<M, 2 * DFF, DM / 2, 8, 256> SO;
        for (int it = bx; it < SO::nTail * 8; it += G) {
            const int tu = it >> 3, ai = (it >> 2) & 1, m = it & 3; const pg8::Unit u = pg8::unpack_unit(SO::WO::map(SO::R * 256 + tu));
            const int wr = wave >> 2, wc = wave & 3, fr = lane & 15, fq = lane >> 4;
            const pg8::u32x4* sp = (const pg8::u32x4*)(ws + WS_R5) + (size_t)(tu * 8) * 16 * 512 + tid;
            pg8::f32x4 v[2][2];
#pragma unroll
            for (int bj = 0; bj < 2; ++bj) { pg8::unpack8(sp[((ai * 2 + bj) * 4 + m) * 512], v[bj][0], v[bj][1]);
#pragma unroll
                for (int p = 1; p < 8; ++p) { pg8::f32x4 c0, c1; pg8::unpack8(sp[((size_t)p * 16 + ((ai * 2 + bj) * 4 + m)) * 512], c0, c1); v[bj][0] = v[bj][0] + c0; v[bj][1] = v[bj][1] + c1; } }
            const int row = u.pm * 256 + wr * 64 + fr + ai * 128 + m * 16, cq = u.pn * 256 + wc * 32 + 8 * fq; const float sa = SA[row];
            const pg8::f32x4 g0 = v[0][0] * (*(const pg8::f32x4*)(SB + cq) * sa), g1 = v[0][1] * (*(const pg8::f32x4*)(SB + cq + 4) * sa);
            const pg8::f32x4 u0 = v[1][0] * (*(const pg8::f32x4*)(SB + cq + 128) * sa), u1 = v[1][1] * (*(const pg8::f32x4*)(SB + cq + 132) * sa);
            const size_t off = (size_t)row * DFF + u.pn * 128 + wc * 32 + 8 * fq;
            *(pg8::u32x4*)(HB + off) = pg8::pack8(g0 * pg8::sigm4(g0) * u0, g1 * pg8::sigm4(g1) * u1);
        }
#endif
        if (BOTH(9)) GRID_BAR();
    }
    if (IN(10)) {
        pg8::Gemm g{HB, WT_DN, M, DM, DFF}; typedef pg8::TailSplitOrderT<MP, M, DM, DFF, 4> SO; SO S; S.init(G, bx);
        pg8::EpiBf16Parts E{FB, XT, MP, MSMP};
        pg8::gemm_phase<pg8::EpiBf16Parts, SO, true, true>(lds + RING_OFF, g, S, E);
        if (BOTH(10)) GRID_BAR();
    }
    if (IN(11)) {
        const float* g_post_ffn = in_ptr(26);
        for (int m = gw; m < M; m += NGW) {
            const GAS f32x4* g3 = (const GAS f32x4*)g_post_ffn + 2 * lane;
            const GAS v4u* ob = (const GAS v4u*)(OB + (size_t)m * DM) + lane; const GAS v4u* fb = (const GAS v4u*)(FB + (size_t)m * DM) + lane;
            GAS f32x4* yo = (GAS f32x4*)(out + OUT_Y + (size_t)m * DM) + 2 * lane;
            f32x4 v[8][2]; float s = 0.f;
            if (m < MP) {
#pragma unroll
                for (int j = 0; j < 8; ++j) pg8::unpack8(fb[64 * j], v[j][0], v[j][1]);
            } else {
                const GAS v4u* xp = (const GAS v4u*)(XT + (size_t)(m - MP) * DM) + lane;
#pragma unroll
                for (int j = 0; j < 8; ++j) { f32x4 a0, a1; pg8::unpack8(xp[64 * j], a0, a1);
#pragma unroll
                    for (int p = 1; p < 4; ++p) { f32x4 c0, c1; pg8::unpack8(xp[64 * j + (size_t)p * MSMP * DM / 8], c0, c1); a0 = a0 + c0; a1 = a1 + c1; }
                    v[j][0] = a0; v[j][1] = a1; }
            }
#pragma unroll
            for (int j = 0; j < 8; ++j)
#pragma unroll
                for (int q = 0; q < 2; ++q) s += (v[j][q].x * v[j][q].x + v[j][q].y * v[j][q].y) + (v[j][q].z * v[j][q].z + v[j][q].w * v[j][q].w);
            const float rstd = 1.0f / sqrtf(wave_sum(s) * (1.0f / DM) + EPS);
#pragma unroll
            for (int j = 0; j < 8; ++j) { f32x4 o0, o1; pg8::unpack8(ob[64 * j], o0, o1);
                yo[128 * j] = o0 + v[j][0] * rstd * g3[128 * j];
                yo[128 * j + 1] = o1 + v[j][1] * rstd * g3[128 * j + 1]; }
        }
    }
#undef IN
#undef BOTH
#undef GRID_BAR
}

extern "C" void kernel_launch(void* const* d_in, const int* in_sizes, int n_in, void* d_out, int out_size, void* d_ws, size_t ws_size, hipStream_t stream) {
    static int grid = 0;
    if (grid == 0) {
        if (n_in != 27 || out_size != (int)OUT_END || ws_size < WS_END) { fprintf(stderr, "kernel_launch: unexpected shapes: n_in %d out %d ws %zu (need %zu)\n", n_in, out_size, ws_size, (size_t)WS_END); grid = -1; return; }
        int dev = 0, cus = 0, per_cu = 0;
        if (hipGetDevice(&dev) != hipSuccess || hipDeviceGetAttribute(&cus, hipDeviceAttributeMultiprocessorCount, dev) != hipSuccess) { grid = -1; return; }
        if (hipFuncSetAttribute((const void*)fwd, hipFuncAttributeMaxDynamicSharedMemorySize, LDS_BYTES) != hipSuccess) { fprintf(stderr, "kernel_launch: hipFuncSetAttribute failed\n"); grid = -1; return; }
        if (hipOccupancyMaxActiveBlocksPerMultiprocessor(&per_cu, (const void*)fwd, NWAVES * 64, LDS_BYTES) != hipSuccess || per_cu < 1) { fprintf(stderr, "kernel_launch: occupancy query says %d\n", per_cu); (void)hipGetLastError(); grid = -1; return; }
        if (cus != 256) { fprintf(stderr, "kernel_launch: built for a 256-CU device, found %d CUs; nothing launched\n", cus); grid = -1; return; }
        grid = cus;
    }
    if (grid < 0) return;
    if (hipMemsetAsync((char*)d_ws + WS_CTL, 0, CTL_ZERO_BYTES, stream) != hipSuccess) return;
    Args a{};
    for (int i = 0; i < 27; ++i) a.in[i] = (const float*)d_in[i];
    a.out = (float*)d_out; a.ws = (unsigned char*)d_ws;
#if defined(MK_PROBE_DUP)
    a.ph_lo = 0; a.ph_hi = MK_PROBE_DUP + 1; hipLaunchKernelGGL(fwd, dim3(grid), dim3(NWAVES * 64), LDS_BYTES, stream, a);
    (void)hipMemsetAsync((char*)d_ws + WS_CTL, 0, CTL_ZERO_BYTES, stream);
    a.ph_lo = MK_PROBE_DUP; a.ph_hi = N_PHASES; hipLaunchKernelGGL(fwd, dim3(grid), dim3(NWAVES * 64), LDS_BYTES, stream, a);
#else
    for (int li = 0; li < N_LAUNCHES; ++li) {
        a.ph_lo = (N_LAUNCHES == 1) ? 0 : li; a.ph_hi = (N_LAUNCHES == 1) ? N_PHASES : li + 1;
        hipLaunchKernelGGL(fwd, dim3(grid), dim3(NWAVES * 64), LDS_BYTES, stream, a);
        if (hipPeekAtLastError() != hipSuccess) { fprintf(stderr, "kernel_launch: launch %d failed\n", li); break; }
    }
#endif
}
```

Measured before the change: 3.385 ms.

## Reorder conv-out/GLU GEMMs, fuse gated merge into GLU epilogue, restructure weight quantization

The conv-out GEMM now runs first and writes plain bf16 parts. The GLU GEMM then fuses the sigmoid-gated merge of both branches into its epilogue, and its sample rows go through split-K with the merge finished in the small fixup phase. Weight int8 quantization is rewritten as a single-pass 32-column strip routine that caches bf16 values in LDS and registers, replacing the separate amax pass and AMX buffer. It also adds L2 prefetch touches in the SSM phase, hoists scale loads in epilogues, and rebalances row loops across waves. The aim is to cut extra memory passes and idle time, at the cost of more complexity and register pressure.

```diff
diff --git a/kernel.hip b/kernel.hip
--- a/kernel.hip
+++ b/kernel.hip
@@ -266,6 +266,38 @@
                 ob.st((unsigned)off * 2u, 0u, pack8(o0, o1)); }
     }
 };
+struct EpiGluMerge {
+    static constexpr bool PERM = true, AFTER_DRAIN = false;
+    const bf16_t *SGA, *SGB, *CO; bf16_t* GS; bf16_t* MG; int MW, MT;
+    __device__ __forceinline__ void operator()(const f32x4 (&acc)[2][2][4][2], const Unit& u, int wr, int wc, int fr, int fq) const {
+        const int row0 = u.pm * BM + wr * 64 + fr, col = u.pn * 128 + wc * 32 + 8 * fq;
+        const OutBuf ob(MG, (size_t)9216 * 4096 * 2), ia(SGA, (size_t)9216 * 4096), ib(SGB, (size_t)9216 * 4096);
+        if (u.pm * BM < MW) {
+            const OutBuf ic(CO, (size_t)9216 * 4096 * 2);
+            u32x2 ga[2][4], gb[2][4]; u32x4 cc[2][4];
+#pragma unroll
+            for (int ai = 0; ai < 2; ++ai)
+#pragma unroll
+                for (int m = 0; m < 4; ++m) { const unsigned off = (unsigned)((row0 + ai * HALF + m * 16) * 4096 + col); ga[ai][m] = ia.ld8(off); gb[ai][m] = ib.ld8(off); cc[ai][m] = ic.ld(off * 2u); }
+            __builtin_amdgcn_sched_barrier(0);
+#pragma unroll
+            for (int ai = 0; ai < 2; ++ai)
+#pragma unroll
+                for (int m = 0; m < 4; ++m) { const unsigned off = (unsigned)((row0 + ai * HALF + m * 16) * 4096 + col);
+                    f32x4 a0, a1, b0, b1, c0, c1; unpack8u(ga[ai][m], a0, a1); unpack8u(gb[ai][m], b0, b1); unpack8(cc[ai][m], c0, c1);
+                    const f32x4 o0 = a0 * acc[ai][0][m][0] * sigm4(acc[ai][1][m][0]) + b0 * c0, o1 = a1 * acc[ai][0][m][1] * sigm4(acc[ai][1][m][1]) + b1 * c1;
+                    ob.st(off * 2u, 0u, pack8(o0, o1)); }
+        } else {
+            const OutBuf og(GS, (size_t)2 * MT * 8192 * 2); const unsigned v0 = (unsigned)((u.part * MT + (row0 - MW)) * 8192 + u.pn * BM + wc * 32 + 8 * fq) * 2u;
+#pragma unroll
+            for (int ai = 0; ai < 2; ++ai)
+#pragma unroll
+                for (int m = 0; m < 4; ++m)
+#pragma unroll
+                    for (int bj = 0; bj < 2; ++bj) og.st(v0, (unsigned)((ai * HALF + m * 16) * 8192 + bj * HALF) * 2u, pack8(acc[ai][bj][m][0], acc[ai][bj][m][1]));
+        }
+    }
+};
 struct EpiConvOut {
     static constexpr bool PERM = true, AFTER_DRAIN = false;
     const bf16_t *SGB, *M1; bf16_t* MG; bf16_t* XT; int MW, MT;
@@ -347,10 +379,16 @@
         f32x4 sb[2][2];
 #pragma unroll
         for (int bj = 0; bj < 2; ++bj) { sb[bj][0] = *(const f32x4*)(SB + cq + bj * HALF); sb[bj][1] = *(const f32x4*)(SB + cq + bj * HALF + 4); }
+        float sav[2][4];
 #pragma unroll
         for (int ai = 0; ai < 2; ++ai)
 #pragma unroll
-            for (int m = 0; m < 4; ++m) { const float sa = SA[row0 + ai * HALF + m * 16];
+            for (int m = 0; m < 4; ++m) sav[ai][m] = SA[row0 + ai * HALF + m * 16];
+        __builtin_amdgcn_sched_barrier(0);
+#pragma unroll
+        for (int ai = 0; ai < 2; ++ai)
+#pragma unroll
+            for (int m = 0; m < 4; ++m) { const float sa = sav[ai][m];
 #pragma unroll
                 for (int bj = 0; bj < 2; ++bj)
                     ob.st8(v0 + (unsigned)((ai * HALF + m * 16) * 4096 + bj * HALF), pack8u(sigm4(acc[ai][bj][m][0] * (sb[bj][0] * sa)), sigm4(acc[ai][bj][m][1] * (sb[bj][1] * sa)))); }
@@ -373,10 +411,16 @@
         const int row0 = u.pm * BM + wr * 64 + fr, col = u.pn * 128 + wc * 32 + 8 * fq, cq = u.pn * BM + wc * 32 + 8 * fq;
         const f32x4 sg0 = *(const f32x4*)(SB + cq), sg1 = *(const f32x4*)(SB + cq + 4), su0 = *(const f32x4*)(SB + cq + HALF), su1 = *(const f32x4*)(SB + cq + HALF + 4);
         const OutBuf ob(H, (size_t)9216 * 11008 * 2); const unsigned v0 = (unsigned)(row0 * 11008 + col) * 2u;
+        float sav[2][4];
 #pragma unroll
         for (int ai = 0; ai < 2; ++ai)
 #pragma unroll
-            for (int m = 0; m < 4; ++m) { const float sa = SA[row0 + ai * HALF + m * 16];
+            for (int m = 0; m < 4; ++m) sav[ai][m] = SA[row0 + ai * HALF + m * 16];
+        __builtin_amdgcn_sched_barrier(0);
+#pragma unroll
+        for (int ai = 0; ai < 2; ++ai)
+#pragma unroll
+            for (int m = 0; m < 4; ++m) { const float sa = sav[ai][m];
                 const f32x4 g0 = acc[ai][0][m][0] * (sg0 * sa), g1 = acc[ai][0][m][1] * (sg1 * sa);
                 ob.st(v0, (unsigned)((ai * HALF + m * 16) * 11008) * 2u, pack8(g0 * sigm4(g0) * (acc[ai][1][m][0] * (su0 * sa)), g1 * sigm4(g1) * (acc[ai][1][m][1] * (su1 * sa)))); }
     }
@@ -621,36 +665,6 @@
     }
 }
 
-__device__ __forceinline__ void q8_strip(const float* W, int Nsrc, int c0, signed char* WT8, float* SB, int r0, LAS unsigned char* lds, int wave, int lane) {
-    LAS float* red = (LAS float*)(lds + 12288); LAS unsigned* scr = (LAS unsigned*)(lds + wave * 16384);
-    const float* src = W + (size_t)(wave * 512) * Nsrc + c0 + lane;
-    float amax = 0.f;
-    for (int t = 0; t < 8; ++t) { float v[64];
-#pragma unroll
-        for (int i = 0; i < 64; ++i) v[i] = src[(size_t)(t * 64 + i) * Nsrc];
-#pragma unroll
-        for (int i = 0; i < 64; ++i) amax = fmaxf(amax, fabsf(v[i])); }
-    red[wave * 64 + lane] = amax;
-    __syncthreads();
-    float cmax = 0.f;
-#pragma unroll
-    for (int w = 0; w < 8; ++w) cmax = fmaxf(cmax, red[w * 64 + lane]);
-    const float qs = cmax > 0.f ? 127.0f / cmax : 0.f;
-    if (wave == 0) SB[r0 + lane] = cmax * (1.0f / 127.0f);
-    for (int t = 0; t < 8; ++t) { float v[64];
-#pragma unroll
-        for (int i = 0; i < 64; ++i) v[i] = src[(size_t)(t * 64 + i) * Nsrc];
-#pragma unroll
-        for (int i = 0; i < 16; ++i) scr[i * 66 + lane] = q8pack((f32x4){v[4 * i] * qs, v[4 * i + 1] * qs, v[4 * i + 2] * qs, v[4 * i + 3] * qs});
-        LDS_WAIT(); asm volatile("" ::: "memory");
-        const int c = lane & 3;
-#pragma unroll
-        for (int jj = 0; jj < 4; ++jj) { const int n = (lane >> 2) + 16 * jj; const LAS unsigned* sq = scr + (4 * c) * 66 + n;
-            v4u o; o.x = sq[0]; o.y = sq[66]; o.z = sq[132]; o.w = sq[198];
-            *(GAS v4u*)(WT8 + (size_t)(r0 + n) * 4096 + wave * 512 + t * 64 + 16 * c) = o; }
-        LDS_WAIT(); asm volatile("" ::: "memory"); }
-    __syncthreads();
-}
 #define TR_LOAD(v, t) do { _Pragma("unroll") for (int i = 0; i < 16; ++i) v[i] = __builtin_nontemporal_load(src + (size_t)((t) * 64 + i) * (size_t)(Nsrc >> 2)); __builtin_amdgcn_sched_barrier(0); } while (0)
 #define TR_EMIT_BF(v, t) do { _Pragma("unroll") for (int e = 0; e < 4; ++e) { v4u o0, o1; \
         o0.x = pk2w(v[0][e], v[1][e]); o0.y = pk2w(v[2][e], v[3][e]); o0.z = pk2w(v[4][e], v[5][e]); o0.w = pk2w(v[6][e], v[7][e]); \
@@ -679,6 +693,46 @@
     signed char* dst = WT8 + (size_t)(r0 + 4 * q) * 4096 + k0 + 16 * h;
     TR_PIPE3(TR_EMIT_I8);
 }
+__device__ __forceinline__ void q8_strip32(const float* W, int Nsrc, int c0, signed char* WT8, float* SB, int r0, LAS unsigned char* slots, LAS float* red, int wave, int lane) {
+    const int q = lane & 7, h = lane >> 3;
+    const __amdgpu_buffer_rsrc_t rs = __builtin_amdgcn_make_buffer_rsrc((void*)(W + (size_t)(wave * 512) * Nsrc + c0), (short)0, (int)(512u * (unsigned)Nsrc * 4u), 0x00020000);
+    const unsigned voff = ((unsigned)(64 * h) * (unsigned)Nsrc + 4u * q) * 4u;
+    LAS v4u* sl = (LAS v4u*)slots + lane;
+    v4u pkr[4][4]; f32x4 mx = (f32x4){0.f, 0.f, 0.f, 0.f};
+#pragma unroll
+    for (int t = 0; t < 8; ++t) { f32x4 v[8];
+#pragma unroll
+        for (int i = 0; i < 8; ++i) v[i] = __builtin_bit_cast(f32x4, __builtin_amdgcn_raw_buffer_load_b128(rs, voff, (t * 8 + i) * Nsrc * 4, 2));
+        __builtin_amdgcn_sched_barrier(0);
+#pragma unroll
+        for (int i = 0; i < 8; ++i) { mx.x = fmaxf(mx.x, fabsf(v[i].x)); mx.y = fmaxf(mx.y, fabsf(v[i].y)); mx.z = fmaxf(mx.z, fabsf(v[i].z)); mx.w = fmaxf(mx.w, fabsf(v[i].w)); }
+#pragma unroll
+        for (int e = 0; e < 4; ++e) { v4u w; w.x = pg8::cvt_pk_bf16(v[0][e], v[1][e]); w.y = pg8::cvt_pk_bf16(v[2][e], v[3][e]); w.z = pg8::cvt_pk_bf16(v[4][e], v[5][e]); w.w = pg8::cvt_pk_bf16(v[6][e], v[7][e]);
+            if (t < 4) sl[64 * (t * 4 + e)] = w; else pkr[e][t - 4] = w; }
+        __builtin_amdgcn_sched_barrier(0); }
+#pragma unroll
+    for (int o = 8; o < 64; o <<= 1) { mx.x = fmaxf(mx.x, __shfl_xor(mx.x, o)); mx.y = fmaxf(mx.y, __shfl_xor(mx.y, o)); mx.z = fmaxf(mx.z, __shfl_xor(mx.z, o)); mx.w = fmaxf(mx.w, __shfl_xor(mx.w, o)); }
+    if (lane < 8) *(LAS f32x4*)(red + wave * 32 + 4 * q) = mx;
+    __syncthreads();
+    f32x4 cm = *(const LAS f32x4*)(red + 4 * q);
+#pragma unroll
+    for (int w = 1; w < 8; ++w) { const f32x4 r = *(const LAS f32x4*)(red + w * 32 + 4 * q); cm.x = fmaxf(cm.x, r.x); cm.y = fmaxf(cm.y, r.y); cm.z = fmaxf(cm.z, r.z); cm.w = fmaxf(cm.w, r.w); }
+    if (wave == 0 && lane < 8) *(GAS f32x4*)(SB + r0 + 4 * q) = cm * (1.0f / 127.0f);
+    signed char* dst = WT8 + (size_t)(r0 + 4 * q) * 4096 + wave * 512 + 64 * h;
+#define Q8S_PACK(wa, wb) do { v4u o; \
+        o.x = q8pack((f32x4){bflo(wa.x), bfhi(wa.x), bflo(wa.y), bfhi(wa.y)} * sc); o.y = q8pack((f32x4){bflo(wa.z), bfhi(wa.z), bflo(wa.w), bfhi(wa.w)} * sc); \
+        o.z = q8pack((f32x4){bflo(wb.x), bfhi(wb.x), bflo(wb.y), bfhi(wb.y)} * sc); o.w = q8pack((f32x4){bflo(wb.z), bfhi(wb.z), bflo(wb.w), bfhi(wb.w)} * sc); \
+        __builtin_nontemporal_store(o, dp); } while (0)
+#pragma unroll
+    for (int e = 0; e < 4; ++e) { const float sc = cm[e] > 0.f ? 127.0f / cm[e] : 0.f;
+#pragma unroll
+        for (int j = 0; j < 4; ++j) { GAS v4u* dp = (GAS v4u*)(dst + (size_t)e * 4096 + 16 * j);
+            if (j < 2) { const v4u wa = sl[64 * ((2 * j) * 4 + e)], wb = sl[64 * ((2 * j + 1) * 4 + e)]; Q8S_PACK(wa, wb); }
+            else { const v4u wa = pkr[e][2 * (j - 2)], wb = pkr[e][2 * (j - 2) + 1]; Q8S_PACK(wa, wb); } }
+        __builtin_amdgcn_sched_barrier(0); }
+#undef Q8S_PACK
+    __syncthreads();
+}
 struct Args { const float* in[27]; float* out; unsigned char* ws; int ph_lo, ph_hi; };
 __device__ __forceinline__ const float* in_ptr(int i) {
     const __attribute__((address_space(4))) char* ka = (const __attribute__((address_space(4))) char*)__builtin_amdgcn_kernarg_segment_ptr();
@@ -702,6 +756,9 @@
 #pragma unroll
     for (int f = 0; f < 16; ++f) WA[f] = SSM_LDF(f);
     __builtin_amdgcn_sched_barrier(0);
+    const unsigned pfo = (unsigned)(84 * wave + lane) * 128u;
+    unsigned pf = __builtin_amdgcn_raw_buffer_load_b32(rsF, pfo, 0, 0) ^ __builtin_amdgcn_raw_buffer_load_b32(rsF, pfo + 64u * 128u, 0, 0);
+    __builtin_amdgcn_sched_barrier(0);
 #pragma unroll
     for (int f = 0; f < 16; ++f) WB[f] = SSM_LDF(16 + f);
     __builtin_amdgcn_sched_barrier(0);
@@ -806,6 +863,7 @@
       SSM_OUT(3, acc3); }
 #undef SSM_OUT
 #undef SSM_LDF
+    asm volatile("" :: "v"(pf));
 }
 
 __global__ void __launch_bounds__(NWAVES * 64, 2) fwd(Args args) {
@@ -824,7 +882,7 @@
     bf16* HN = (bf16*)(ws + WS_R0); bf16* YS = (bf16*)(ws + WS_R0); bf16* YC = (bf16*)(ws + WS_R0 + A36); bf16* HF = (bf16*)(ws + WS_R0);
     bf16* U = (bf16*)(ws + WS_R1); bf16* Z = (bf16*)(ws + WS_R1 + A36); bf16* M1 = (bf16*)(ws + WS_R6 + A72);
     bf16* CB = (bf16*)(ws + WS_R2); bf16* SGA = (bf16*)(ws + WS_R3); bf16* SGB = (bf16*)(ws + WS_R4); bf16* MG = (bf16*)(ws + WS_R5);
-    signed char* HN8 = (signed char*)(ws + WS_R5); signed char* WT_IN8 = (signed char*)(ws + WS_WIN + (size_t)64 * MiB); float* SAH = (float*)(ws + WS_SS1 + 131072); float* SBIN = (float*)(ws + WS_SS2 + 131072); signed char* HF8 = (signed char*)(ws + WS_R0); signed char* WT_UP8 = (signed char*)(ws + WS_WUP); float* SA = (float*)(ws + WS_SS1 + 65536); float* SB = (float*)(ws + WS_SS2); float* AMX = (float*)(ws + WS_R6 + A72);       bf16* OB = (bf16*)(ws + WS_R6); bf16* FB = (bf16*)(ws + WS_R6 + A72); bf16* XT = (bf16*)(ws + WS_WIN);   float* RS1 = (float*)(ws + WS_SS1); bf16* HB = (bf16*)(ws + WS_H);
+    signed char* HN8 = (signed char*)(ws + WS_R5); signed char* WT_IN8 = (signed char*)(ws + WS_WIN + (size_t)64 * MiB); float* SAH = (float*)(ws + WS_SS1 + 131072); float* SBIN = (float*)(ws + WS_SS2 + 131072); signed char* HF8 = (signed char*)(ws + WS_R0); signed char* WT_UP8 = (signed char*)(ws + WS_WUP); float* SA = (float*)(ws + WS_SS1 + 65536); float* SB = (float*)(ws + WS_SS2);      bf16* OB = (bf16*)(ws + WS_R6); bf16* FB = (bf16*)(ws + WS_R6 + A72); bf16* GS = (bf16*)(ws + WS_WIN + (size_t)64 * MiB);   bf16* XT = (bf16*)(ws + WS_WIN);   float* RS1 = (float*)(ws + WS_SS1); bf16* HB = (bf16*)(ws + WS_H);
 
     for (int u = tid; u < 64; u += NWAVES * 64) MISC[u] = 0u;
     __syncthreads();
@@ -834,6 +892,7 @@
     const int lo = args.ph_lo, hi = args.ph_hi;
 #define IN(k) (lo <= (k) && (k) < hi)
 #define BOTH(k) (IN(k) && IN((k) + 1))
+#define ROW_LOOP(m, LIMIT, EXTRA) for (int k_ = 0, m = gw; k_ < 5; ++k_, m = (k_ < 4 ? gw + k_ * NGW : (G == 256 ? (wave < 4 ? MP + vcu * 4 + wave : (wave == 7 ? (EXTRA) : (LIMIT))) : gw + 4 * NGW))) if (m < (LIMIT))
 
     if (IN(0)) {
         const float* x_prompt = in_ptr(0); const float* x_sample = in_ptr(1); const float* meta = in_ptr(5); const float* g_pre_mix = in_ptr(6); const float* w_in = in_ptr(7);
@@ -886,29 +945,17 @@
             __syncthreads();
         }
         LAS unsigned* scr = (LAS unsigned*)(lds + RING_OFF + wave * 16384);
-        if (bx >= G - NG) { const int st = bx - (G - NG);
-            q8_strip(w_in, INCOLS, 8192 + 64 * st, WT_IN8, SBIN, 64 * st, lds + RING_OFF, wave, lane); }
-        constexpr int I_IN = (DM / 64) * (8192 / 64);
+        for (int st = bx; st < (2 * DM) / 32; st += G)
+            q8_strip32(w_in, INCOLS, 8192 + 32 * st, WT_IN8, SBIN, 32 * st, lds + RING_OFF + wave * 16384, (LAS float*)(lds + TOT_OFF), wave, lane);
+        constexpr int I_IN = (DM / 256) * (8192 / 64);
         for (int it = gw; it < I_IN; it += NGW) {
             const int nblk = 8192 / 64, kb = it / nblk, nb = it % nblk, r0 = nb * 64; int c0;
             if (r0 < 2048) c0 = r0;
             else if (r0 < 6144) { const int q = r0 - 2048; c0 = (((q >> 7) & 1) ? 6144 : 2048) + 128 * (q >> 8) + (q & 127); }
-            else if (r0 < 8192) c0 = 4096 + (r0 - 6144);
-            else c0 = r0;
-            p0_transpose_item(w_in, INCOLS, c0, WT_IN, DM, r0, kb * 64, scr, lane);
-        }
-        for (int it = gw; it < 2 * (DFF / 256) * (DM / 64); it += NGW) {
-            const int kc = it / (2 * (DFF / 256)), sp = it % (2 * (DFF / 256)), sel = sp / (DFF / 256), c0 = (sp % (DFF / 256)) * 256 + 4 * lane;
-            const GAS f32x4* src = (const GAS f32x4*)((sel ? w_ffn_up : w_ffn_gate) + (size_t)(kc * 64) * DFF + c0);
-            f32x4 mx = (f32x4){0.f, 0.f, 0.f, 0.f};
-#pragma unroll
-            for (int t = 0; t < 4; ++t) { f32x4 v[16];
-#pragma unroll
-                for (int i = 0; i < 16; ++i) v[i] = __builtin_nontemporal_load(src + (size_t)(t * 16 + i) * (DFF / 4));
-#pragma unroll
-                for (int i = 0; i < 16; ++i) { mx.x = fmaxf(mx.x, fabsf(v[i].x)); mx.y = fmaxf(mx.y, fabsf(v[i].y)); mx.z = fmaxf(mx.z, fabsf(v[i].z)); mx.w = fmaxf(mx.w, fabsf(v[i].w)); } }
-            *(GAS f32x4*)(AMX + (size_t)kc * (2 * DFF) + 256 * (c0 >> 7) + 128 * sel + (c0 & 127)) = mx; }
-        for (int m = gw; m < M + NMETA; m += NGW) {
+            else c0 = 4096 + (r0 - 6144);
+            tr_lds<4, false>(w_in, INCOLS, c0, WT_IN, DM, r0, kb * 256, lds + RING_OFF + wave * 16384, lane);
+        }
+        ROW_LOOP(m, M + NMETA, vcu < NMETA ? M + vcu : M + NMETA) {
             const float* xr = m < MP ? x_prompt + (size_t)m * DM : (m < M ? x_sample + (size_t)(m - MP) * DM : meta + (size_t)(m - M) * DM);
             bf16* orow = m < M ? HN + (size_t)m * DM : HNM + (size_t)(m - M) * DM;
             rms_row_to_bf16(xr, g_pre_mix, orow, m < M ? HN8 + (size_t)m * DM : nullptr, SAH + (m < M ? m : 0), lane);
@@ -925,15 +972,18 @@
 #ifdef MK_PROBE_C2
         for (int rep = 0; rep < 2; ++rep) {
 #endif
-        constexpr int I_UP = (2 * DFF / 64) * (DM / 256), I_GLU = (SSMW / 256) * (2 * DM / 64), I_CO = (CONVW / 256) * (DM / 64), I_O = (DM / 256) * (DM / 64);
+        for (int st = vcu; st < 2 * DFF / 32; st += G) { const int r0 = st * 32;
+            q8_strip32(((r0 >> 7) & 1) ? w_ffn_up : w_ffn_gate, DFF, 128 * (r0 >> 8) + (r0 & 127), WT_UP8, SB, r0, lds + RING_OFF + wave * 16384, (LAS float*)(lds + TOT_OFF), wave, lane); }
+        constexpr int I_UP = 0, I_GLU = (SSMW / 256) * (2 * DM / 64), I_CO = (CONVW / 256) * (DM / 64), I_O = (DM / 256) * (DM / 64);
         constexpr int I_DN = (DFF / 128) * (DM / 64), NITEMS = I_UP + I_GLU + I_CO + I_O + I_DN;
-        for (int it = cw0; it < NITEMS; it += cwn) {
+        constexpr int NSTRIP = 2 * DFF / 32, NX = (NCONV == 0) ? (256 - (NSTRIP - 2 * 256)) * NWAVES : 0, NY = (NCONV == 0) ? 128 * 5 : 0;
+        const bool bal = (NCONV == 0) && G == 256;
+        const int na = (bal && vcu >= NSTRIP - 2 * 256) ? 1 : 0, nb = (bal && bx < 128 && wave < 5) ? 1 : 0;
+        const int nx = bal ? NX : 0, ny = bal ? NY : 0;
+        for (int n = 0;; ++n) {
+            const int it = n < na ? (vcu - (NSTRIP - 2 * 256)) * NWAVES + wave : (n < na + nb ? nx + bx * 5 + wave : nx + ny + cw0 + (n - na - nb) * cwn);
+            if (it >= NITEMS) break;
             int r = it;
-            if (r < I_UP) { const int ch = r / (2 * DFF / 64), st = r % (2 * DFF / 64), r0 = st * 64; float cmax = 0.f;
-#pragma unroll
-                for (int c = 0; c < DM / 64; ++c) cmax = fmaxf(cmax, AMX[c * (2 * DFF) + r0 + lane]);
-                if (ch == 0) SB[r0 + lane] = cmax * (1.0f / 127.0f);
-                q8_run<4>(((r0 >> 7) & 1) ? w_ffn_up : w_ffn_gate, DFF, 128 * (r0 >> 8) + (r0 & 127), WT_UP8, r0, ch * 256, cmax > 0.f ? 127.0f / cmax : 0.f, lane); continue; } r -= I_UP;
             if (r < I_GLU) { const int nblk = 2 * DM / 64, kb = r / nblk, nb = r % nblk, r0 = nb * 64; const int c0 = 128 * (r0 >> 8) + (r0 & 127);
                 tr_lds<4, MK_NT_COPY != 0>(((r0 >> 7) & 1) ? w_glu_g : w_glu_v, DM, c0, WT_GLU, SSMW, r0, kb * 256, lds + RING_OFF + wave * 16384, lane); continue; } r -= I_GLU;
             if (r < I_CO) { const int nblk = DM / 64, kb = r / nblk, nb = r % nblk; tr_lds<4, MK_NT_COPY != 0>(w_conv_out, DM, nb * 64, WT_CO, CONVW, nb * 64, kb * 256, lds + RING_OFF + wave * 16384, lane); continue; } r -= I_CO;
@@ -998,7 +1048,14 @@
             LAS unsigned char* wb = lds + RING_OFF + wave * SSM_WB; int par = 0;
             for (int it = bx; it < NBATCH * NG; it += G) {
                 const int g = __builtin_amdgcn_readfirstlane(G == 256 ? 64 * ((bx >> 2) & 1) + 32 * (it >> 8) + (bx >> 3) : it >> 2), b = __builtin_amdgcn_readfirstlane(it & 3);
+                unsigned pfn = 0u;
+                if (G == 256 && it + G < NBATCH * NG) { const unsigned char* fr2 = ws + WS_FR + (size_t)(g + 32) * NFRAG * 1024; const unsigned l0 = (unsigned)(84 * wave + lane) * 128u;
+                    pfn = *(const GAS unsigned*)(fr2 + l0) ^ (lane < 20 ? *(const GAS unsigned*)(fr2 + l0 + 64u * 128u) : 0u);
+                    const bf16* u2 = U + (size_t)(b * SEQ + 256 * wave + lane) * SSMW + (g + 32) * 16;
+#pragma unroll
+                    for (int i = 0; i < 4; ++i) pfn ^= *(const GAS unsigned*)(u2 + (size_t)(64 * i) * SSMW); }
                 ssm_tile<true>(wb, (LAS float*)(lds + TOT_OFF + par * 4096), U, YS, ws + WS_FR + (size_t)g * NFRAG * 1024, LB, SMETA, st_re, st_im, out, g, b, b * SEQ + 256 * wave, wave, lane);
+                asm volatile("" :: "v"(pfn));
                 par ^= 1; }
             for (int it = bx; it < NG / 2; it += G) {
                 const int g = __builtin_amdgcn_readfirstlane(2 * it + (wave >> 2)), tile = wave & 3;
@@ -1046,28 +1103,33 @@
     }
 
     if (IN(3)) {
-        pg8::Gemm g{YS, WT_GLU, M, 2 * DM, SSMW}; typedef pg8::StaticOrderT<M, 2 * DM, SSMW> SO; SO S; S.init(G, bx);
-        pg8::EpiGlu E{SGA, M1};
-        pg8::gemm_phase<pg8::EpiGlu, SO, true, true>(lds + RING_OFF, g, S, E);
+        pg8::Gemm g{YC, WT_CO, M, DM, CONVW}; typedef pg8::TailSplitOrderT<MP, M, DM, CONVW, 4> SO; SO S; S.init(G, bx);
+        pg8::EpiBf16Parts E{M1, XT, MP, MSMP};
+        pg8::gemm_phase<pg8::EpiBf16Parts, SO, true, true>(lds + RING_OFF, g, S, E);
         if (BOTH(3)) GRID_BAR();
     }
     if (IN(4)) {
-        pg8::Gemm g{YC, WT_CO, M, DM, CONVW}; typedef pg8::TailSplitOrderT<MP, M, DM, CONVW, 4> SO; SO S; S.init(G, bx);
-        pg8::EpiConvOut E{SGB, M1, MG, XT, MP, MSMP};
-        pg8::gemm_phase<pg8::EpiConvOut, SO, true, true>(lds + RING_OFF, g, S, E);
+        pg8::Gemm g{YS, WT_GLU, M, 2 * DM, SSMW}; typedef pg8::TailSplitOrderT<MP, M, 2 * DM, SSMW, 2> SO; SO S; S.init(G, bx);
+        pg8::EpiGluMerge E{SGA, SGB, M1, GS, MG, MP, MSMP};
+        pg8::gemm_phase<pg8::EpiGluMerge, SO, true, true>(lds + RING_OFF, g, S, E);
         if (BOTH(4)) GRID_BAR();
     }
     if (IN(5)) {
         for (int it = gw; it < 2 * MSMP; it += NGW) {
             const int r = it >> 1, cbase = (it & 1) * 2048; const size_t ro = (size_t)(MP + r) * DM + cbase;
             const GAS v4u* xp = (const GAS v4u*)(XT + (size_t)r * DM + cbase) + lane;
-            const GAS v4u* m1 = (const GAS v4u*)(M1 + ro) + lane; const GAS v2u* sg = (const GAS v2u*)((const GAS unsigned char*)SGB + ro) + lane; GAS v4u* mg = (GAS v4u*)(MG + ro) + lane;
-#pragma unroll
-            for (int j = 0; j < 4; ++j) { f32x4 a0, a1; pg8::unpack8(xp[64 * j], a0, a1);
-#pragma unroll
-                for (int p = 1; p < 4; ++p) { f32x4 c0, c1; pg8::unpack8(xp[64 * j + (size_t)p * MSMP * DM / 8], c0, c1); a0 = a0 + c0; a1 = a1 + c1; }
-                f32x4 b0, b1, s0, s1; pg8::unpack8(m1[64 * j], b0, b1); { const v2u w = sg[64 * j]; pg8::u32x2 w2; w2.x = w.x; w2.y = w.y; pg8::unpack8u(w2, s0, s1); }
-                mg[64 * j] = pg8::pack8(b0 + s0 * a0, b1 + s1 * a1); }
+            const GAS v2u* sa = (const GAS v2u*)((const GAS unsigned char*)SGA + ro) + lane; const GAS v2u* sg = (const GAS v2u*)((const GAS unsigned char*)SGB + ro) + lane; GAS v4u* mg = (GAS v4u*)(MG + ro) + lane;
+#pragma unroll
+            for (int j = 0; j < 4; ++j) {
+                const int c = cbase + 512 * j + 8 * lane; const GAS v4u* gp = (const GAS v4u*)(GS + (size_t)r * 8192 + 256 * (c >> 7) + (c & 127));
+                f32x4 v0, v1, g0, g1, t0, t1, a0, a1;
+                pg8::unpack8(gp[0], v0, v1); pg8::unpack8(gp[(size_t)MSMP * 8192 / 8], t0, t1); v0 = v0 + t0; v1 = v1 + t1;
+                pg8::unpack8(gp[16], g0, g1); pg8::unpack8(gp[16 + (size_t)MSMP * 8192 / 8], t0, t1); g0 = g0 + t0; g1 = g1 + t1;
+                pg8::unpack8(xp[64 * j], a0, a1);
+#pragma unroll
+                for (int p = 1; p < 4; ++p) { pg8::unpack8(xp[64 * j + (size_t)p * MSMP * DM / 8], t0, t1); a0 = a0 + t0; a1 = a1 + t1; }
+                f32x4 s0, s1, b0, b1; { const v2u w = sa[64 * j]; pg8::u32x2 w2; w2.x = w.x; w2.y = w.y; pg8::unpack8u(w2, s0, s1); } { const v2u w = sg[64 * j]; pg8::u32x2 w2; w2.x = w.x; w2.y = w.y; pg8::unpack8u(w2, b0, b1); }
+                mg[64 * j] = pg8::pack8(s0 * v0 * pg8::sigm4(g0) + b0 * a0, s1 * v1 * pg8::sigm4(g1) + b1 * a1); }
         }
         if (BOTH(5)) GRID_BAR();
     }
@@ -1079,7 +1141,7 @@
     }
     if (IN(7)) {
         const float* x_prompt = in_ptr(0); const float* x_sample = in_ptr(1); const float* g_post_mix = in_ptr(21); const float* g_pre_ffn = in_ptr(22);
-        for (int m = gw; m < M; m += NGW) {
+        ROW_LOOP(m, M, M) {
             const GAS f32x4* xr = (const GAS f32x4*)(m < MP ? x_prompt + (size_t)m * DM : x_sample + (size_t)(m - MP) * DM) + 2 * lane;
             const GAS f32x4* g1 = (const GAS f32x4*)g_post_mix + 2 * lane; const GAS f32x4* g2 = (const GAS f32x4*)g_pre_ffn + 2 * lane;
             GAS v4u* ob = (GAS v4u*)(OB + (size_t)m * DM) + lane;
@@ -1174,7 +1236,7 @@
     }
     if (IN(11)) {
         const float* g_post_ffn = in_ptr(26);
-        for (int m = gw; m < M; m += NGW) {
+        ROW_LOOP(m, M, M) {
             const GAS f32x4* g3 = (const GAS f32x4*)g_post_ffn + 2 * lane;
             const GAS v4u* ob = (const GAS v4u*)(OB + (size_t)m * DM) + lane; const GAS v4u* fb = (const GAS v4u*)(FB + (size_t)m * DM) + lane;
             GAS f32x4* yo = (GAS f32x4*)(out + OUT_Y + (size_t)m * DM) + 2 * lane;
@@ -1201,6 +1263,7 @@
                 yo[128 * j + 1] = o1 + v[j][1] * rstd * g3[128 * j + 1]; }
         }
     }
+#undef ROW_LOOP
 #undef IN
 #undef BOTH
 #undef GRID_BAR
```

Measured after the change: 3.292 ms. -2.7%, faster.
